# Optimization experiments

Hardware: AMD Instinct MI355X
Metric: run time of the kernel (lower is better)

Reference implementation:

```python
"""Hybrid diffusion / flow-matching backbone layer over latent tokens with parallel head groups.

Per layer (Hymba-style parallel head groups inside a Conformer-style macaron layer):
  x <- x + 1/2 * gate1 * SwiGLU_1(adaLN(RMSNorm(x)))                (half-step FFN before mixing)
  p  = adaLN(RMSNorm(x)) @ W_in                                      (one combined input projection)
       columns -> [GDN q | k | v | z | beta_f, beta_b, a_f, a_b | LRU x-branch | LRU gate-branch]
  head group A: bidirectional chunked Gated DeltaNet (4 heads x 128), centred short conv on q/k/v
  head group B: bidirectional Griffin RG-LRU (512 channels, 8 gate blocks), centred width-4 conv,
                scanned in column-major order of the latent grid
  x <- x + gate2 * concat(A, B) @ W_out                              (one output projection)
  x <- x + 1/2 * gate3 * SwiGLU_2(adaLN(RMSNorm(x)))                (half-step FFN after mixing)
Final RMSNorm.

Context tokens are an un-noised prefix passing through the same weights, modulated by c_ctx; they
only see context tokens; each latent scan starts from its direction's final context state.

Inputs:  x (BATCH, SEQ, D_MODEL), c (BATCH, D_MODEL), ctx (BATCH, CTX_LEN, D_MODEL), c_ctx (D_MODEL,)
Output:  (BATCH, SEQ, D_MODEL) latent stream.
"""
import jax, jax.numpy as jnp
from jax import lax
import numpy as np

D_MODEL = 1024
BATCH = 4
SEQ = 4096
DEPTH = 1

GRID_W = 64
CTX_LEN = 256
D_MIX = D_MODEL
GDN_WIDTH = D_MIX // 2
GDN_HEADS = 4
GDN_DK = GDN_WIDTH // GDN_HEADS
GDN_DV = GDN_WIDTH // GDN_HEADS
GDN_CHUNK = 64
CONV_W = 4
CONV_PAD_L = 2
CONV_PAD_R = 1
LRU_WIDTH = D_MIX - GDN_WIDTH
LRU_BLOCKS = 8
LRU_BW = LRU_WIDTH // LRU_BLOCKS
LRU_C = 8.0
D_FF = 2816
N_MOD = 9
FFN_RESIDUAL = 0.5
EPS = 1e-6

OFF_Z = 3 * GDN_WIDTH
OFF_BA = 4 * GDN_WIDTH
OFF_RX = OFF_BA + 4 * GDN_HEADS
OFF_RG = OFF_RX + LRU_WIDTH
IN_COLS = OFF_RG + LRU_WIDTH


def rms_norm(x, g):
    xf = x.astype(jnp.float32)
    y = xf * lax.rsqrt(jnp.mean(xf * xf, axis=-1, keepdims=True) + EPS)
    return (y * g.astype(jnp.float32)).astype(x.dtype)


def modulate(h, shift, scale):
    return h * (1.0 + scale) + shift


def adaln(cvec, w_ada, b_ada):
    m = jax.nn.silu(cvec) @ w_ada + b_ada
    return jnp.split(m[:, None, :], N_MOD, axis=-1)


def ffn_sublayer(h, mods, g, w1, w3, w2):
    shift, scale, gate = mods
    u = modulate(rms_norm(h, g), shift, scale)
    return h + FFN_RESIDUAL * gate * ((jax.nn.silu(u @ w1) * (u @ w3)) @ w2)


def centred_dwconv(x, w, b=None):
    T = x.shape[1]
    xp = jnp.pad(x, ((0, 0), (CONV_PAD_L, CONV_PAD_R), (0, 0)))
    y = xp[:, 0:T] * w[0]
    for k in range(1, CONV_W):
        y = y + xp[:, k:k + T] * w[k]
    return y if b is None else y + b


def l2norm(t):
    return t * lax.rsqrt(jnp.sum(t * t, axis=-1, keepdims=True) + EPS)


def _ident(t):
    return t


def _flip(t):
    return jnp.flip(t, axis=1)


def to_column_major(t):
    B, T, C = t.shape
    rows = T // GRID_W
    return t.reshape(B, rows, GRID_W, C).transpose(0, 2, 1, 3).reshape(B, T, C)


def from_column_major(t):
    B, T, C = t.shape
    rows = T // GRID_W
    return t.reshape(B, GRID_W, rows, C).transpose(0, 2, 1, 3).reshape(B, T, C)


def gdn_chunk_scan(q, k, v, g, beta, s0, with_output):
    """Chunked gated delta rule  S_t = e^{g_t}(I - b_t k_t k_t^T) S_{t-1} + b_t k_t v_t^T,  o_t = S_t^T q_t.
    q,k (B,T,H,DK); v (B,T,H,DV); g,beta (B,T,H); s0 (B,H,DK,DV). Returns (o or None, final state)."""
    B, T, H, DK = q.shape
    DV = v.shape[-1]
    N = T // GDN_CHUNK

    def chunks(t):
        t = t.reshape((B, N, GDN_CHUNK, H) + t.shape[3:])
        return jnp.moveaxis(t, (1, 3), (0, 2))

    qc, kc, vc, gc, bc = chunks(q), chunks(k), chunks(v), chunks(g), chunks(beta)
    gcum = jnp.cumsum(gc, axis=-1)
    idx = jnp.arange(GDN_CHUNK)
    incl = idx[:, None] >= idx[None, :]
    strict = idx[:, None] > idx[None, :]
    diff = gcum[..., :, None] - gcum[..., None, :]
    decay = jnp.exp(jnp.where(incl, diff, -jnp.inf))
    kb = kc * bc[..., None]
    kk = jnp.einsum('nbhid,nbhjd->nbhij', kb, kc)
    a_mat = jnp.where(strict, kk * decay, 0.0) + jnp.eye(GDN_CHUNK, dtype=jnp.float32)
    rhs = jnp.concatenate([vc * bc[..., None], kb * jnp.exp(gcum)[..., None]], axis=-1)
    sol = lax.linalg.triangular_solve(a_mat, rhs, left_side=True, lower=True, unit_diagonal=True)
    u, w = sol[..., :DV], sol[..., DV:]

    if with_output:
        attn = jnp.where(incl, jnp.einsum('nbhid,nbhjd->nbhij', qc, kc) * decay, 0.0)

        def step_out(s, inp):
            q_n, k_n, u_n, w_n, g_n, attn_n = inp
            v_new = u_n - jnp.einsum('bhcd,bhde->bhce', w_n, s)
            g_last = g_n[..., -1:]
            out = (jnp.einsum('bhcd,bhde->bhce', q_n * jnp.exp(g_n)[..., None], s)
                   + jnp.einsum('bhij,bhje->bhie', attn_n, v_new))
            k_dec = k_n * jnp.exp(g_last - g_n)[..., None]
            s = s * jnp.exp(g_last)[..., None] + jnp.einsum('bhcd,bhce->bhde', k_dec, v_new)
            return s, out

        s_fin, out = lax.scan(step_out, s0, (qc, kc, u, w, gcum, attn))
        out = jnp.moveaxis(out, (0, 2), (1, 3)).reshape(B, T, H, DV)
        return out, s_fin

    def step_state(s, inp):
        k_n, u_n, w_n, g_n = inp
        v_new = u_n - jnp.einsum('bhcd,bhde->bhce', w_n, s)
        g_last = g_n[..., -1:]
        k_dec = k_n * jnp.exp(g_last - g_n)[..., None]
        s = s * jnp.exp(g_last)[..., None] + jnp.einsum('bhcd,bhce->bhde', k_dec, v_new)
        return s, None

    s_fin, _ = lax.scan(step_state, s0, (kc, u, w, gcum))
    return None, s_fin


def gdn_prepare(p, conv_w, a_log, dt_bias):
    B, T, _ = p.shape
    qkv = jax.nn.silu(centred_dwconv(p[..., :OFF_Z], conv_w)).astype(jnp.float32)
    q, k, v = jnp.split(qkv, 3, axis=-1)
    q = l2norm(q.reshape(B, T, GDN_HEADS, GDN_DK)) * (GDN_DK ** -0.5)
    k = l2norm(k.reshape(B, T, GDN_HEADS, GDN_DK))
    v = v.reshape(B, T, GDN_HEADS, GDN_DV)
    z = p[..., OFF_Z:OFF_BA]
    ba = p[..., OFF_BA:OFF_RX].astype(jnp.float32).reshape(B, T, 4, GDN_HEADS)
    beta = jax.nn.sigmoid(ba[:, :, 0:2])
    g = -jnp.exp(a_log.astype(jnp.float32)) * jax.nn.softplus(ba[:, :, 2:4] + dt_bias)
    return q, k, v, z, beta, g


def gdn_gated_norm(o, z, norm_w):
    B, T = o.shape[:2]
    zf = z.astype(jnp.float32).reshape(B, T, GDN_HEADS, GDN_DV)
    y = o * lax.rsqrt(jnp.mean(o * o, axis=-1, keepdims=True) + EPS) * norm_w.astype(jnp.float32) * jax.nn.silu(zf)
    return y.reshape(B, T, GDN_WIDTH)


def gdn_group(p_lat, p_ctx, conv_w, a_log, dt_bias, norm_w, with_ctx_out):
    q_l, k_l, v_l, z_l, beta_l, g_l = gdn_prepare(p_lat, conv_w, a_log, dt_bias)
    q_c, k_c, v_c, z_c, beta_c, g_c = gdn_prepare(p_ctx, conv_w, a_log, dt_bias)
    B = p_lat.shape[0]
    o_l, o_c = None, None
    for d in range(2):
        f = _flip if d else _ident
        s0 = jnp.zeros((B, GDN_HEADS, GDN_DK, GDN_DV), jnp.float32)
        oc, s_ctx = gdn_chunk_scan(f(q_c), f(k_c), f(v_c), f(g_c[:, :, d]), f(beta_c[:, :, d]), s0, with_ctx_out)
        ol, _ = gdn_chunk_scan(f(q_l), f(k_l), f(v_l), f(g_l[:, :, d]), f(beta_l[:, :, d]), s_ctx, True)
        o_l = f(ol) if o_l is None else o_l + f(ol)
        if with_ctx_out:
            o_c = f(oc) if o_c is None else o_c + f(oc)
    y_l = gdn_gated_norm(o_l, z_l, norm_w)
    y_c = gdn_gated_norm(o_c, z_c, norm_w) if with_ctx_out else None
    return y_l, y_c


def _lin_combine(e1, e2):
    a1, b1 = e1
    a2, b2 = e2
    return a1 * a2, a2 * b1 + b2


def rglru_scan(xs, w_gate, b_gate, lam, h0, reset_first):
    """Griffin RG-LRU over axis 1. xs (B,T,C) f32; w_gate (2,NB,BW,BW) [recurrence, input];
    b_gate (2,C); lam (C,); h0 (B,C)."""
    B, T, C = xs.shape
    xg = xs.reshape(B, T, LRU_BLOCKS, LRU_BW)
    gates = jax.nn.sigmoid(jnp.einsum('btnc,gncd->gbtnd', xg, w_gate.astype(jnp.float32)).reshape(2, B, T, C)
                           + b_gate.astype(jnp.float32)[:, None, None, :])
    r, i = gates[0], gates[1]
    log_a = -LRU_C * jax.nn.softplus(-lam.astype(jnp.float32)) * r
    a = jnp.exp(log_a)
    mult = jnp.sqrt(-jnp.expm1(2.0 * log_a))
    if reset_first:
        mult = mult.at[:, 0].set(1.0)
    b = mult * (i * xs)
    a_cum, h = lax.associative_scan(_lin_combine, (a, b), axis=1)
    return h + a_cum * h0[:, None, :]


def lru_group(p_lat, p_ctx, conv_w, conv_b, w_gate, b_gate, lam, with_ctx_out):
    x_l = centred_dwconv(to_column_major(p_lat[..., OFF_RX:OFF_RG]), conv_w, conv_b).astype(jnp.float32)
    x_c = centred_dwconv(p_ctx[..., OFF_RX:OFF_RG], conv_w, conv_b).astype(jnp.float32)
    B = p_lat.shape[0]
    h_l, h_c = None, None
    for d in range(2):
        f = _flip if d else _ident
        hc = rglru_scan(f(x_c), w_gate[d], b_gate[d], lam[d], jnp.zeros((B, LRU_WIDTH), jnp.float32), True)
        hl = rglru_scan(f(x_l), w_gate[d], b_gate[d], lam[d], hc[:, -1], False)
        h_l = f(hl) if h_l is None else h_l + f(hl)
        if with_ctx_out:
            h_c = f(hc) if h_c is None else h_c + f(hc)
    y_l = from_column_major(h_l) * jax.nn.gelu(p_lat[..., OFF_RG:].astype(jnp.float32))
    y_c = h_c * jax.nn.gelu(p_ctx[..., OFF_RG:].astype(jnp.float32)) if with_ctx_out else None
    return y_l, y_c


def token_mixing(p_lat, p_ctx, w_out, gdn_conv_w, gdn_a_log, gdn_dt_bias, gdn_norm_w,
                 lru_conv_w, lru_conv_b, lru_w_gate, lru_b_gate, lru_lambda, with_ctx_out):
    dt = p_lat.dtype
    a_l, a_c = gdn_group(p_lat, p_ctx, gdn_conv_w, gdn_a_log, gdn_dt_bias, gdn_norm_w, with_ctx_out)
    b_l, b_c = lru_group(p_lat, p_ctx, lru_conv_w, lru_conv_b, lru_w_gate, lru_b_gate, lru_lambda, with_ctx_out)
    y_l = jnp.concatenate([a_l, b_l], axis=-1).astype(dt) @ w_out
    y_c = jnp.concatenate([a_c, b_c], axis=-1).astype(dt) @ w_out if with_ctx_out else None
    return y_l, y_c


def setup_inputs(seed: int = 0) -> dict:
    key = jax.random.key(seed)
    ks = jax.random.split(key, 24)
    nrm = jax.random.normal
    f32 = jnp.float32
    x = nrm(ks[0], (BATCH, SEQ, D_MODEL), f32)
    c = nrm(ks[1], (BATCH, D_MODEL), f32)
    ctx = nrm(ks[2], (BATCH, CTX_LEN, D_MODEL), f32)
    c_ctx = nrm(ks[3], (D_MODEL,), f32)
    w_ada = nrm(ks[4], (DEPTH, D_MODEL, N_MOD * D_MODEL), f32) * (0.5 * D_MODEL ** -0.5)
    b_ada = nrm(ks[5], (DEPTH, N_MOD * D_MODEL), f32) * 0.01
    norm_g = 1.0 + 0.1 * nrm(ks[6], (DEPTH, 3, D_MODEL), f32)
    ffn_w1 = nrm(ks[7], (DEPTH, 2, D_MODEL, D_FF), f32) * D_MODEL ** -0.5
    ffn_w3 = nrm(ks[8], (DEPTH, 2, D_MODEL, D_FF), f32) * D_MODEL ** -0.5
    ffn_w2 = nrm(ks[9], (DEPTH, 2, D_FF, D_MODEL), f32) * D_FF ** -0.5
    w_in = nrm(ks[10], (DEPTH, D_MODEL, IN_COLS), f32) * D_MODEL ** -0.5
    w_out = nrm(ks[11], (DEPTH, D_MIX, D_MODEL), f32) * D_MIX ** -0.5
    gdn_conv_w = nrm(ks[12], (DEPTH, CONV_W, 3 * GDN_WIDTH), f32) * CONV_W ** -0.5
    gdn_a_log = jnp.log(jax.random.uniform(ks[13], (DEPTH, 2, GDN_HEADS), f32, 1.0, 16.0))
    dt = jnp.exp(jax.random.uniform(ks[14], (DEPTH, 2, GDN_HEADS), f32, np.log(1e-3), np.log(1e-1)))
    gdn_dt_bias = dt + jnp.log(-jnp.expm1(-dt))
    gdn_norm_w = 1.0 + 0.1 * nrm(ks[15], (DEPTH, GDN_DV), f32)
    lru_conv_w = nrm(ks[16], (DEPTH, CONV_W, LRU_WIDTH), f32) * CONV_W ** -0.5
    lru_conv_b = nrm(ks[17], (DEPTH, LRU_WIDTH), f32) * 0.01
    lru_w_gate = nrm(ks[18], (DEPTH, 2, 2, LRU_BLOCKS, LRU_BW, LRU_BW), f32) * LRU_BW ** -0.5
    lru_b_gate = nrm(ks[19], (DEPTH, 2, 2, LRU_WIDTH), f32) * 0.1
    a_pow = jax.random.uniform(ks[20], (DEPTH, 2, LRU_WIDTH), f32, 0.9, 0.999) ** (1.0 / LRU_C)
    lru_lambda = jnp.log(a_pow) - jnp.log1p(-a_pow)
    final_norm_g = 1.0 + 0.1 * nrm(ks[21], (D_MODEL,), f32)
    return {"x": x, "c": c, "ctx": ctx, "c_ctx": c_ctx, "w_ada": w_ada, "b_ada": b_ada,
            "norm_g": norm_g, "ffn_w1": ffn_w1, "ffn_w3": ffn_w3, "ffn_w2": ffn_w2,
            "w_in": w_in, "w_out": w_out, "gdn_conv_w": gdn_conv_w, "gdn_a_log": gdn_a_log,
            "gdn_dt_bias": gdn_dt_bias, "gdn_norm_w": gdn_norm_w, "lru_conv_w": lru_conv_w,
            "lru_conv_b": lru_conv_b, "lru_w_gate": lru_w_gate, "lru_b_gate": lru_b_gate,
            "lru_lambda": lru_lambda, "final_norm_g": final_norm_g}


def reference(x, c, ctx, c_ctx, w_ada, b_ada, norm_g, ffn_w1, ffn_w3, ffn_w2, w_in, w_out,
              gdn_conv_w, gdn_a_log, gdn_dt_bias, gdn_norm_w, lru_conv_w, lru_conv_b,
              lru_w_gate, lru_b_gate, lru_lambda, final_norm_g):
    h_lat, h_ctx = x, ctx
    for l in range(DEPTH):
        last = l == DEPTH - 1
        m_lat = adaln(c, w_ada[l], b_ada[l])
        m_ctx = adaln(c_ctx[None, :], w_ada[l], b_ada[l])
        h_lat = ffn_sublayer(h_lat, m_lat[0:3], norm_g[l, 0], ffn_w1[l, 0], ffn_w3[l, 0], ffn_w2[l, 0])
        h_ctx = ffn_sublayer(h_ctx, m_ctx[0:3], norm_g[l, 0], ffn_w1[l, 0], ffn_w3[l, 0], ffn_w2[l, 0])
        p_lat = modulate(rms_norm(h_lat, norm_g[l, 1]), m_lat[3], m_lat[4]) @ w_in[l]
        p_ctx = modulate(rms_norm(h_ctx, norm_g[l, 1]), m_ctx[3], m_ctx[4]) @ w_in[l]
        y_lat, y_ctx = token_mixing(p_lat, p_ctx, w_out[l], gdn_conv_w[l], gdn_a_log[l], gdn_dt_bias[l],
                                    gdn_norm_w[l], lru_conv_w[l], lru_conv_b[l], lru_w_gate[l],
                                    lru_b_gate[l], lru_lambda[l], not last)
        h_lat = h_lat + m_lat[5] * y_lat
        h_lat = ffn_sublayer(h_lat, m_lat[6:9], norm_g[l, 2], ffn_w1[l, 1], ffn_w3[l, 1], ffn_w2[l, 1])
        if not last:
            h_ctx = h_ctx + m_ctx[5] * y_ctx
            h_ctx = ffn_sublayer(h_ctx, m_ctx[6:9], norm_g[l, 2], ffn_w1[l, 1], ffn_w3[l, 1], ffn_w2[l, 1])
    return rms_norm(h_lat, final_norm_g)
```

## Files before the change

kernel.hip:

```cpp
#include <hip/hip_runtime.h>
#include <hip/hip_cooperative_groups.h>
#include <cstdio>
#include <cstdint>
namespace cg = cooperative_groups;

#ifndef ONE_LAUNCH
#define ONE_LAUNCH 1
#endif

#define LAS __attribute__((address_space(3)))
typedef unsigned short bf16_t;
typedef short bf16x8 __attribute__((ext_vector_type(8)));
typedef float f32x4 __attribute__((ext_vector_type(4)));
typedef float f32x2 __attribute__((ext_vector_type(2)));
typedef unsigned u32x4 __attribute__((ext_vector_type(4)));
typedef unsigned u32x2 __attribute__((ext_vector_type(2)));

constexpr int D = 1024, NB = 4, SEQ = 4096, CTXL = 256, FF = 2816;
constexpr int M_LAT = NB * SEQ, M_CTX = NB * CTXL, M_TOT = M_LAT + M_CTX;
constexpr int NMOD = 9 * D;
constexpr int IN_COLS = 3088, NIN = 3328;
constexpr int NCH = 68;
constexpr float EPS = 1e-6f;

constexpr size_t MiB = 1u << 20;
constexpr size_t WS_MODS = 1 * MiB, WS_BA = 2 * MiB, WS_GC = 4 * MiB, WS_LSUM = 5 * MiB, WS_LCAR = 7 * MiB + MiB / 2;
constexpr size_t WS_WOUT = 10 * MiB, WS_W1B = 12 * MiB, WS_W2B = 23 * MiB;
constexpr size_t WS_PA = 29 * MiB, WS_PB = 80 * MiB, WS_HID = 29 * MiB, WS_OF = 29 * MiB, WS_OB = 45 * MiB;
constexpr size_t WS_U = 131 * MiB, WS_W1A = 165 * MiB, WS_W2A = 176 * MiB, WS_WIN = 182 * MiB, WS_H1CTX = 189 * MiB;
constexpr size_t WS_QG = 131 * MiB, WS_KG = 148 * MiB, WS_WB = 165 * MiB, WS_UB = 199 * MiB, WS_ATT = 233 * MiB, WS_MIX = 131 * MiB;
constexpr size_t WS_END = 256 * MiB;
constexpr int LDS_BYTES = 147456;

__device__ __forceinline__ unsigned f2bf(float f) { unsigned u = __builtin_bit_cast(unsigned, f); return (u + 0x7fffu + ((u >> 16) & 1u)) >> 16; }
__device__ __forceinline__ unsigned pk2(float lo, float hi) { return f2bf(lo) | (f2bf(hi) << 16); }
__device__ __forceinline__ float bf2f(unsigned h) { return __builtin_bit_cast(float, h << 16); }
__device__ __forceinline__ float wave_sum(float v) {
#pragma unroll
    for (int o = 1; o < 64; o <<= 1) v += __shfl_xor(v, o);
    return v;
}
__device__ __forceinline__ float sigmoidf_(float x) { return __builtin_amdgcn_rcpf(1.f + __expf(-x)); }
__device__ __forceinline__ float siluf_(float x) { return x * __builtin_amdgcn_rcpf(1.f + __expf(-x)); }
__device__ __forceinline__ float softplusf_(float x) { return x > 20.f ? x : log1pf(__expf(x)); }
__device__ __forceinline__ float geluf_(float x) { const float t = 0.7978845608f * (x + 0.044715f * x * x * x); return x * __builtin_amdgcn_rcpf(1.f + __expf(-2.f * t)); }
#define LDS_WAIT() asm volatile("s_waitcnt lgkmcnt(0)" ::: "memory")
#define BAR_LDS() do { asm volatile("s_waitcnt lgkmcnt(0)" ::: "memory"); __builtin_amdgcn_s_barrier(); asm volatile("" ::: "memory"); } while (0)

namespace pg8 {
constexpr int BM = 256, BK = 64, HALF = 128, HTB = HALF * BK * 2, NXCD = 8, WGM = 8;
__host__ __device__ __forceinline__ int lds_byte(int r, int c) { const int st = (r >> 4) * 2 + (c >> 5), rr = r & 15, cc = c & 31, ob = rr * 64 + cc * 2; return st * 1024 + (ob ^ (((ob >> 9) & 1) << 5)); }
__host__ __device__ __forceinline__ void stage_rc(int b, int& R, int& C) { const int st = b / 1024, sb = b % 1024, swz = sb ^ (((sb >> 9) & 1) << 5); R = (st >> 1) * 16 + swz / 64; C = (st & 1) * 32 + (swz % 64) / 2; }
struct Unit { int pm, pn; };
struct Gemm { const bf16_t* A; const bf16_t* Bt; int M, N, K; };
struct StaticOrder {
    int nM, nN, nwg, G, c;
    __device__ void init(int M, int N, int G_, int c_) { nM = M / BM; nN = N / BM; nwg = nM * nN; G = G_; c = c_; }
    __device__ bool next(int i, Unit& u) const {
        const long L = (long)i * G + c; if (L >= nwg) return false;
        int wgid = (int)L; { const int q = nwg / NXCD, r = nwg % NXCD, xcd = wgid % NXCD, off = wgid / NXCD; wgid = (xcd < r ? xcd * (q + 1) : r * (q + 1) + (xcd - r) * q) + off; }
        const int nig = WGM * nN, gid = wgid / nig, fm = gid * WGM, gsz = (nM - fm) < WGM ? (nM - fm) : WGM;
        u.pm = fm + ((wgid % nig) % gsz); u.pn = (wgid % nig) / gsz; return true;
    }
};
template <class Epi, bool ALIGN_EPI>
__device__ __forceinline__ void gemm_phase(LAS unsigned char* lds, const Gemm g, const StaticOrder& S, const Epi& E) {
    const int tid = threadIdx.x, wid = __builtin_amdgcn_readfirstlane(tid >> 6), lane = tid & 63, wr = wid >> 2, wc = wid & 3, fr = lane & 15, fq = lane >> 4;
    const int K = g.K, nt = K / BK;
    unsigned voffA[2];
#pragma unroll
    for (int i = 0; i < 2; ++i) { int R, C; stage_rc(tid * 16 + i * 8192, R, C); voffA[i] = (unsigned)(R * K + C) * 2u; }
    const size_t kstep = (size_t)(BK * 2);
    const size_t hstep = (size_t)HALF * K * 2;
    const size_t tstep = 2 * hstep;
    const unsigned ldsw = (unsigned)wid * 1024u;
    const int aoff = lds_byte(wr * 64 + fr, fq * 8), boff = lds_byte(wc * 32 + fr, fq * 8);
#define PG8_SA(b, h) (((b) * 2 + (h)) * HTB)
#define PG8_SB(b, h) ((4 + (b) * 2 + (h)) * HTB)
#define PG8_STAGE(bufoff, gbase, voff) do { _Pragma("unroll") for (int _i = 0; _i < 2; ++_i) \
        __builtin_amdgcn_global_load_lds((const unsigned*)((const char*)(gbase) + (voff)[_i]), (LAS unsigned*)(lds + (bufoff) + ldsw + _i * 8192), 16, 0, 0); } while (0)
#define PG8_LDA(dst, b, h) do { _Pragma("unroll") for (int m = 0; m < 4; ++m) _Pragma("unroll") for (int k = 0; k < 2; ++k) dst[m][k] = *(const LAS bf16x8*)(lds + PG8_SA(b, h) + aoff + m * 2048 + k * 1024); } while (0)
#define PG8_LDB(dst, b, h) do { _Pragma("unroll") for (int n = 0; n < 2; ++n) _Pragma("unroll") for (int k = 0; k < 2; ++k) dst[n][k] = *(const LAS bf16x8*)(lds + PG8_SB(b, h) + boff + n * 2048 + k * 1024); } while (0)
#define PG8_MMA(ai, bj, At, Bt) do { __builtin_amdgcn_s_setprio(1); _Pragma("unroll") for (int m = 0; m < 4; ++m) _Pragma("unroll") for (int n = 0; n < 2; ++n) _Pragma("unroll") for (int k = 0; k < 2; ++k) \
        acc[ai][bj][m][n] = __builtin_amdgcn_mfma_f32_16x16x32_bf16(Bt[n][k], At[m][k], acc[ai][bj][m][n], 0, 0, 0); __builtin_amdgcn_s_setprio(0); } while (0)
#define PG8_WAIT_V(n) asm volatile("s_waitcnt vmcnt(" #n ")" ::: "memory")
#define PG8_WAIT_L(n) asm volatile("s_waitcnt lgkmcnt(" #n ")" ::: "memory")
#define PG8_BAR __builtin_amdgcn_s_barrier()
#define PG8_SCHED __builtin_amdgcn_sched_barrier(0)
    Unit cur, nxt; int ui = 0;
    if (!S.next(0, cur)) return;
    f32x4 acc[2][2][4][2];
#pragma unroll
    for (int a = 0; a < 2; ++a)
#pragma unroll
        for (int b = 0; b < 2; ++b)
#pragma unroll
            for (int m = 0; m < 4; ++m)
#pragma unroll
                for (int n = 0; n < 2; ++n) acc[a][b][m][n] = (f32x4){0.f, 0.f, 0.f, 0.f};
    bf16x8 At[4][2], B0[2][2], B1[2][2];
    const char* cA = (const char*)g.A + (size_t)cur.pm * tstep; const char* cB = (const char*)g.Bt + (size_t)cur.pn * tstep;
    PG8_STAGE(PG8_SB(0, 0), cB, voffA); PG8_STAGE(PG8_SB(0, 1), cB + hstep, voffA); PG8_STAGE(PG8_SA(0, 0), cA, voffA); PG8_STAGE(PG8_SA(0, 1), cA + hstep, voffA);
    if (wr == 1) PG8_BAR;
    PG8_WAIT_V(2); PG8_BAR;
    PG8_STAGE(PG8_SB(1, 0), cB + kstep, voffA); PG8_STAGE(PG8_SA(1, 0), cA + kstep, voffA); PG8_STAGE(PG8_SB(1, 1), cB + hstep + kstep, voffA);
    PG8_WAIT_V(6); PG8_BAR;
    for (;;) {
        const bool has_next = S.next(ui + 1, nxt);
        const char* nA = has_next ? (const char*)g.A + (size_t)nxt.pm * tstep : cA; const char* nB = has_next ? (const char*)g.Bt + (size_t)nxt.pn * tstep : cB;
        for (int t = 0; t < nt; t += 2) {
            const bool last = (t == nt - 2);
            const char* a1 = cA + (size_t)(t + 1) * kstep;
            const char* a2 = last ? nA : cA + (size_t)(t + 2) * kstep; const char* b2 = last ? nB : cB + (size_t)(t + 2) * kstep;
            const char* a3 = a2 + kstep; const char* b3 = b2 + kstep;
            PG8_LDB(B0, 0, 0); PG8_LDB(B1, 0, 1); PG8_SCHED; PG8_LDA(At, 0, 0); PG8_STAGE(PG8_SA(1, 1), a1 + hstep, voffA);
            PG8_WAIT_V(8); PG8_WAIT_L(0); PG8_BAR; PG8_MMA(0, 0, At, B0); PG8_MMA(0, 1, At, B1); PG8_BAR; PG8_SCHED;
            PG8_LDA(At, 0, 1); PG8_STAGE(PG8_SB(0, 0), b2, voffA); PG8_STAGE(PG8_SB(0, 1), b2 + hstep, voffA); PG8_STAGE(PG8_SA(0, 0), a2, voffA);
            PG8_WAIT_V(8); PG8_WAIT_L(0); PG8_BAR; PG8_MMA(1, 0, At, B0); PG8_MMA(1, 1, At, B1); PG8_BAR; PG8_SCHED;
            PG8_LDB(B0, 1, 0); PG8_LDB(B1, 1, 1); PG8_SCHED; PG8_LDA(At, 1, 0); PG8_STAGE(PG8_SA(0, 1), a2 + hstep, voffA);
            PG8_WAIT_V(8); PG8_WAIT_L(0); PG8_BAR; PG8_MMA(0, 0, At, B0); PG8_MMA(0, 1, At, B1); PG8_BAR; PG8_SCHED;
            PG8_LDA(At, 1, 1); PG8_STAGE(PG8_SB(1, 0), b3, voffA); PG8_STAGE(PG8_SB(1, 1), b3 + hstep, voffA); PG8_STAGE(PG8_SA(1, 0), a3, voffA);
            PG8_WAIT_V(8); PG8_WAIT_L(0); PG8_BAR; PG8_MMA(1, 0, At, B0); PG8_MMA(1, 1, At, B1); PG8_BAR; PG8_SCHED;
        }
        if constexpr (ALIGN_EPI) { if (wr == 0) PG8_BAR; }
        E(acc, cur, wr, wc, fr, fq);
        if (!has_next) break;
#pragma unroll
        for (int a = 0; a < 2; ++a)
#pragma unroll
            for (int b = 0; b < 2; ++b)
#pragma unroll
                for (int m = 0; m < 4; ++m)
#pragma unroll
                    for (int n = 0; n < 2; ++n) acc[a][b][m][n] = (f32x4){0.f, 0.f, 0.f, 0.f};
        cur = nxt; cA = nA; cB = nB; ++ui;
        if constexpr (ALIGN_EPI) { if (wr == 1) PG8_BAR; }
    }
    PG8_WAIT_V(0);
    if constexpr (!ALIGN_EPI) { if (wr == 0) PG8_BAR; }
    PG8_BAR;
#undef PG8_SA
#undef PG8_SB
#undef PG8_STAGE
#undef PG8_LDA
#undef PG8_LDB
#undef PG8_MMA
#undef PG8_WAIT_V
#undef PG8_WAIT_L
#undef PG8_BAR
#undef PG8_SCHED
}

struct EpiSwiglu {
    bf16_t* H;
    __device__ __forceinline__ void operator()(const f32x4 (&acc)[2][2][4][2], const Unit& u, int wr, int wc, int fr, int fq) const {
        const int row0 = u.pm * BM + wr * 64 + fr, col0 = u.pn * 128 + wc * 32 + 4 * fq;
#pragma unroll
        for (int ai = 0; ai < 2; ++ai)
#pragma unroll
            for (int m = 0; m < 4; ++m) { bf16_t* rowp = H + (size_t)(row0 + ai * HALF + m * 16) * FF + col0;
#pragma unroll
                for (int n = 0; n < 2; ++n) { const f32x4 gt = acc[ai][0][m][n], up = acc[ai][1][m][n];
                    u32x2 w; w.x = pk2(siluf_(gt[0]) * up[0], siluf_(gt[1]) * up[1]); w.y = pk2(siluf_(gt[2]) * up[2], siluf_(gt[3]) * up[3]);
                    *(u32x2*)(rowp + n * 16) = w; } }
    }
};
struct EpiRes {
    const float* res_lat; const float* res_ctx; float* out_lat; float* out_ctx; const float* gate; float coef;
    __device__ __forceinline__ void operator()(const f32x4 (&acc)[2][2][4][2], const Unit& u, int wr, int wc, int fr, int fq) const {
        const bool isctx = u.pm >= 64; const int mr = isctx ? 4 : (u.pm >> 4);
        const int lrow0 = (isctx ? (u.pm - 64) : u.pm) * BM + wr * 64 + fr, col0 = u.pn * BM + wc * 32 + 4 * fq;
        const float* res = isctx ? res_ctx : res_lat; float* out = isctx ? out_ctx : out_lat;
        const float* gp = gate + (size_t)mr * NMOD + col0;
        f32x4 gv[2][2];
#pragma unroll
        for (int bj = 0; bj < 2; ++bj)
#pragma unroll
            for (int n = 0; n < 2; ++n) gv[bj][n] = *(const f32x4*)(gp + bj * HALF + n * 16) * coef;
#pragma unroll
        for (int ai = 0; ai < 2; ++ai)
#pragma unroll
            for (int m = 0; m < 4; ++m) { const size_t ro = (size_t)(lrow0 + ai * HALF + m * 16) * D + col0;
#pragma unroll
                for (int bj = 0; bj < 2; ++bj)
#pragma unroll
                    for (int n = 0; n < 2; ++n) { const f32x4 r = *(const f32x4*)(res + ro + bj * HALF + n * 16);
                        *(f32x4*)(out + ro + bj * HALF + n * 16) = r + gv[bj][n] * acc[ai][bj][m][n]; } }
    }
};
struct EpiIn {
    bf16_t* PA; bf16_t* PB; float* BA;
    __device__ __forceinline__ void operator()(const f32x4 (&acc)[2][2][4][2], const Unit& u, int wr, int wc, int fr, int fq) const {
        const int row0 = u.pm * BM + wr * 64 + fr;
        if (u.pn == 12) {
            if (wc == 0) {
#pragma unroll
                for (int ai = 0; ai < 2; ++ai)
#pragma unroll
                    for (int m = 0; m < 4; ++m) *(f32x4*)(BA + (size_t)(row0 + ai * HALF + m * 16) * 16 + 4 * fq) = acc[ai][0][m][0];
            }
            return;
        }
        bf16_t* base = (u.pn < 6) ? PA : PB; const int col0 = (u.pn % 6) * BM + wc * 32 + 4 * fq;
#pragma unroll
        for (int ai = 0; ai < 2; ++ai)
#pragma unroll
            for (int m = 0; m < 4; ++m) { bf16_t* rowp = base + (size_t)(row0 + ai * HALF + m * 16) * 1536 + col0;
#pragma unroll
                for (int bj = 0; bj < 2; ++bj)
#pragma unroll
                    for (int n = 0; n < 2; ++n) { const f32x4 v = acc[ai][bj][m][n]; u32x2 w; w.x = pk2(v[0], v[1]); w.y = pk2(v[2], v[3]); *(u32x2*)(rowp + bj * HALF + n * 16) = w; } }
    }
};
}

__device__ __forceinline__ void transpose_item(const float* W, int N, int k0, int src_col0, int nvalid, bf16_t* WT, int Kp, int dst_row0, float* scr, int lane) {
#pragma unroll 8
    for (int i = 0; i < 32; ++i) { const int kk = 2 * i + (lane >> 5), n = lane & 31; scr[kk * 33 + n] = (n < nvalid) ? W[(size_t)(k0 + kk) * N + src_col0 + n] : 0.f; }
    LDS_WAIT();
    const int c = lane & 7;
#pragma unroll
    for (int j = 0; j < 4; ++j) { const int n = (lane >> 3) + 8 * j; const float* s = scr + (8 * c) * 33 + n;
        u32x4 o; o.x = pk2(s[0 * 33], s[1 * 33]); o.y = pk2(s[2 * 33], s[3 * 33]); o.z = pk2(s[4 * 33], s[5 * 33]); o.w = pk2(s[6 * 33], s[7 * 33]);
        *(u32x4*)(WT + (size_t)(dst_row0 + n) * Kp + k0 + 8 * c) = o; }
    LDS_WAIT();
}

struct Ptrs {
    const float *x, *c, *ctx, *cctx, *w_ada, *b_ada, *norm_g, *w1, *w3, *w2, *w_in, *w_out, *gconv, *galog, *gdtb, *gnormw, *lconv, *lconvb, *lwg, *lbg, *llam, *fng;
    float* out; unsigned char* ws;
};

__device__ __forceinline__ void phase_prologue(const Ptrs& P, unsigned char* lds, int tid, int lane, int wave, int bid, int G) {
    float* mods = (float*)(P.ws + WS_MODS);
    {
        float* sc = (float*)lds;
        for (int i = tid; i < 5 * D; i += 512) { const int r = i >> 10, k = i & 1023; const float v = (r < 4) ? P.c[r * D + k] : P.cctx[k]; sc[i] = siluf_(v); }
        __syncthreads();
        float* red = (float*)(lds + 20480);
        for (int it = bid; it < NMOD / 64; it += G) {
            const int n0 = it * 64, cq = tid & 15, kl = tid >> 4;
            float acc[5][4];
#pragma unroll
            for (int r = 0; r < 5; ++r)
#pragma unroll
                for (int j = 0; j < 4; ++j) acc[r][j] = 0.f;
#pragma unroll 4
            for (int i = 0; i < 32; ++i) { const int k = kl + 32 * i; const f32x4 w = *(const f32x4*)(P.w_ada + (size_t)k * NMOD + n0 + 4 * cq);
#pragma unroll
                for (int r = 0; r < 5; ++r) { const float s = sc[r * D + k];
#pragma unroll
                    for (int j = 0; j < 4; ++j) acc[r][j] += s * w[j]; } }
#pragma unroll
            for (int r = 0; r < 5; ++r)
#pragma unroll
                for (int j = 0; j < 4; ++j) red[(kl * 16 + cq) * 20 + r * 4 + j] = acc[r][j];
            __syncthreads();
            if (tid < 320) { const int cq2 = tid / 20, rj = tid % 20; float s = 0.f;
                for (int k2 = 0; k2 < 32; ++k2) s += red[(k2 * 16 + cq2) * 20 + rj];
                const int r = rj >> 2, n = n0 + 4 * cq2 + (rj & 3); mods[r * NMOD + n] = s + P.b_ada[n]; }
            __syncthreads();
        }
        __syncthreads();
    }
    {
        float* scr = (float*)(lds + wave * 16384);
        const int gw = bid * 8 + wave, NGW = G * 8;
        bf16_t* W1A = (bf16_t*)(P.ws + WS_W1A); bf16_t* W2A = (bf16_t*)(P.ws + WS_W2A); bf16_t* W1B = (bf16_t*)(P.ws + WS_W1B); bf16_t* W2B = (bf16_t*)(P.ws + WS_W2B);
        bf16_t* WIN = (bf16_t*)(P.ws + WS_WIN); bf16_t* WOUT = (bf16_t*)(P.ws + WS_WOUT);
        constexpr int I_UP = 16 * 88, I_DN = 44 * 32, I_IN = 16 * 97, I_OUT = 16 * 32;
        constexpr int NITEMS = 6 * I_UP + I_IN + I_OUT;
        static_assert(I_UP == I_DN, "item counts");
        for (int it = gw; it < NITEMS; it += NGW) {
            int r = it;
            if (r < 6 * I_UP) {
                const int seg = r / I_UP; r -= seg * I_UP; const int layer = seg / 3, kind = seg % 3;
                if (kind < 2) { const int kb = r / 88, nbk = r % 88, sc0 = 32 * nbk; const float* W = (kind == 0 ? P.w1 : P.w3) + (size_t)layer * D * FF;
                    transpose_item(W, FF, 64 * kb, sc0, 32, layer ? W1B : W1A, D, 256 * (sc0 / 128) + (sc0 % 128) + (kind ? 128 : 0), scr, lane); }
                else { const int kb = r / 32, nbk = r % 32; transpose_item(P.w2 + (size_t)layer * FF * D, D, 64 * kb, 32 * nbk, 32, layer ? W2B : W2A, FF, 32 * nbk, scr, lane); }
                continue;
            }
            r -= 6 * I_UP;
            if (r < I_IN) { const int kb = r / 97, g = r % 97;
                if (g < 64) transpose_item(P.w_in, IN_COLS, 64 * kb, 32 * g, 32, WIN, D, 32 * g, scr, lane);
                else if (g < 96) transpose_item(P.w_in, IN_COLS, 64 * kb, 2064 + 32 * (g - 64), 32, WIN, D, 2048 + 32 * (g - 64), scr, lane);
                else transpose_item(P.w_in, IN_COLS, 64 * kb, 2048, 16, WIN, D, 3072, scr, lane);
                continue; }
            r -= I_IN;
            { const int kb = r / 32, nbk = r % 32; transpose_item(P.w_out, D, 64 * kb, 32 * nbk, 32, WOUT, D, 32 * nbk, scr, lane); }
        }
        u32x4* z = (u32x4*)(WIN + (size_t)3104 * D);
        for (int i = bid * 512 + tid; i < 224 * D * 2 / 16; i += G * 512) z[i] = (u32x4){0u, 0u, 0u, 0u};
    }
}

__device__ __forceinline__ void phase_norm_mod(const float* src_lat, const float* src_ctx, int nrows, const float* g, const float* mods, int shift_idx, int scale_idx, bf16_t* U, int gw, int NGW, int lane) {
    for (int m = gw; m < nrows; m += NGW) {
        const float* xrow = (m < M_LAT) ? src_lat + (size_t)m * D : src_ctx + (size_t)(m - M_LAT) * D;
        const int mr = (m < M_LAT) ? (m >> 12) : 4;
        const float* sh = mods + (size_t)mr * NMOD + shift_idx * D; const float* sc = mods + (size_t)mr * NMOD + scale_idx * D;
        f32x4 v[4]; float ss = 0.f;
#pragma unroll
        for (int j = 0; j < 4; ++j) { v[j] = *(const f32x4*)(xrow + 4 * lane + 256 * j); ss += (v[j][0] * v[j][0] + v[j][1] * v[j][1]) + (v[j][2] * v[j][2] + v[j][3] * v[j][3]); }
        const float rstd = rsqrtf(wave_sum(ss) * (1.f / D) + EPS);
#pragma unroll
        for (int j = 0; j < 4; ++j) { const int col = 4 * lane + 256 * j;
            const f32x4 gv = *(const f32x4*)(g + col), sv = *(const f32x4*)(sc + col), hv = *(const f32x4*)(sh + col);
            const f32x4 y = v[j] * rstd * gv * (sv + 1.f) + hv;
            u32x2 w; w.x = pk2(y[0], y[1]); w.y = pk2(y[2], y[3]); *(u32x2*)(U + (size_t)m * D + col) = w; }
    }
}

constexpr int KP = 132;
__device__ __attribute__((noinline)) void gdn_solve(const LAS float* src, const LAS float* scl, const LAS float* A, bf16_t* dst, int base, int stride) {
    float x[64];
#pragma unroll
    for (int i = 0; i < 64; ++i) x[i] = 0.f;
#pragma unroll
    for (int i = 0; i < 64; ++i) {
        float s0 = src[base + i * stride] * scl[i], s1 = 0.f, s2 = 0.f, s3 = 0.f;
#pragma unroll
        for (int j4 = 0; j4 < (i + 3) / 4; ++j4) { const f32x4 av = *(const LAS f32x4*)(A + i * 64 + 4 * j4);
            s0 -= av[0] * x[4 * j4]; s1 -= av[1] * x[4 * j4 + 1]; s2 -= av[2] * x[4 * j4 + 2]; s3 -= av[3] * x[4 * j4 + 3]; }
        x[i] = (s0 + s1) + (s2 + s3);
        dst[i * 128] = (bf16_t)f2bf(x[i]);
    }
}
__device__ __forceinline__ void gdn_prep_item(const Ptrs& P, unsigned char* lds, int item, int tid, int lane, int wave) {
    const int b = item / (4 * NCH), h = (item / NCH) & 3, cn = item % NCH;
    const bool isctx = cn < 4; const int cl = isctx ? cn : cn - 4, L = isctx ? CTXL : SEQ;
    const int rowbase = isctx ? M_LAT + b * CTXL : b * SEQ;
    const bf16_t* PA = (const bf16_t*)(P.ws + WS_PA); const float* BA = (const float*)(P.ws + WS_BA);
    int lo_ = 0; asm volatile("" : "+v"(lo_));
    float* KF = (float*)(lds + lo_); float* QF = (float*)(lds + lo_ + 33792); float* VF = (float*)(lds + lo_ + 67584);
    float* KKN = (float*)(lds + lo_ + 101376); float* QKN = (float*)(lds + lo_ + 118016);
    float* GS = (float*)(lds + lo_ + 134656);
    float* RB = GS + 128;
    float* RBE = GS + 256;
    float* AD = QF;
    {
        const int c = tid & 127, tg = tid >> 7;
#pragma unroll
        for (int mat = 0; mat < 3; ++mat) {
            const int ch = mat * 512 + h * 128 + c;
            const float w0 = P.gconv[ch], w1 = P.gconv[1536 + ch], w2 = P.gconv[2 * 1536 + ch], w3 = P.gconv[3 * 1536 + ch];
            const int t0 = cl * 64 + tg * 16;
            const bf16_t* src = PA + (size_t)rowbase * 1536 + ch;
            float xm2 = (t0 - 2 >= 0) ? bf2f(src[(size_t)(t0 - 2) * 1536]) : 0.f;
            float xm1 = (t0 - 1 >= 0) ? bf2f(src[(size_t)(t0 - 1) * 1536]) : 0.f;
            float x0 = bf2f(src[(size_t)t0 * 1536]);
            float* dst = (mat == 0 ? QF : (mat == 1 ? KF : VF)) + (tg * 16) * KP + c;
#pragma unroll 4
            for (int i = 0; i < 16; ++i) { const int t = t0 + i; const float xp1 = (t + 1 < L) ? bf2f(src[(size_t)(t + 1) * 1536]) : 0.f;
                const float y = w0 * xm2 + w1 * xm1 + w2 * x0 + w3 * xp1; dst[i * KP] = siluf_(y); xm2 = xm1; xm1 = x0; x0 = xp1; }
        }
    }
    if (tid < 128) {
        const int d = tid >> 6, i = lane, r = d ? 63 - i : i;
        const float* ba = BA + (size_t)(rowbase + cl * 64 + r) * 16;
        const float beta = sigmoidf_(ba[d * 4 + h]);
        float gg = -__expf(P.galog[d * 4 + h]) * softplusf_(ba[(2 + d) * 4 + h] + P.gdtb[d * 4 + h]);
#pragma unroll
        for (int o = 1; o < 64; o <<= 1) { const float t = __shfl_up(gg, o); if (lane >= o) gg += t; }
        GS[d * 64 + i] = gg; RB[d * 64 + i] = beta; RBE[d * 64 + i] = beta * __expf(gg);
        ((float*)(P.ws + WS_GC))[((size_t)((d * 4 + b) * 4 + h) * NCH + cn) * 64 + i] = gg;
    }
    __syncthreads();
    {
        bf16_t* QG = (bf16_t*)(P.ws + WS_QG) + ((size_t)((b * 4 + h) * NCH + cn) * 64) * 128;
        bf16_t* KG = (bf16_t*)(P.ws + WS_KG) + ((size_t)((b * 4 + h) * NCH + cn) * 64) * 128;
#pragma unroll
        for (int tt = 0; tt < 8; ++tt) { const int tok = wave * 8 + tt;
            f32x2 q = *(f32x2*)(QF + tok * KP + 2 * lane), k = *(f32x2*)(KF + tok * KP + 2 * lane);
            const float sq = wave_sum(q[0] * q[0] + q[1] * q[1]), sk = wave_sum(k[0] * k[0] + k[1] * k[1]);
            q = q * (rsqrtf(sq + EPS) * 0.08838834764831845f); k = k * rsqrtf(sk + EPS);
            *(f32x2*)(QF + tok * KP + 2 * lane) = q; *(f32x2*)(KF + tok * KP + 2 * lane) = k;
            *(unsigned*)(QG + tok * 128 + 2 * lane) = pk2(q[0], q[1]); *(unsigned*)(KG + tok * 128 + 2 * lane) = pk2(k[0], k[1]); }
    }
    __syncthreads();
    {
        const int tp = tid & 255, ti = tp >> 4, tj = tp & 15; const float* X = (tid < 256) ? KF : QF; float* OUT = (tid < 256) ? KKN : QKN;
        float acc[4][4];
#pragma unroll
        for (int a = 0; a < 4; ++a)
#pragma unroll
            for (int c = 0; c < 4; ++c) acc[a][c] = 0.f;
#pragma unroll 2
        for (int kq = 0; kq < 32; ++kq) {
            f32x4 av[4], bv[4];
#pragma unroll
            for (int a = 0; a < 4; ++a) { av[a] = *(const f32x4*)(X + (ti + 16 * a) * KP + 4 * kq); bv[a] = *(const f32x4*)(KF + (tj + 16 * a) * KP + 4 * kq); }
#pragma unroll
            for (int a = 0; a < 4; ++a)
#pragma unroll
                for (int c = 0; c < 4; ++c) acc[a][c] += (av[a][0] * bv[c][0] + av[a][1] * bv[c][1]) + (av[a][2] * bv[c][2] + av[a][3] * bv[c][3]);
        }
#pragma unroll
        for (int a = 0; a < 4; ++a)
#pragma unroll
            for (int c = 0; c < 4; ++c) OUT[(ti + 16 * a) * 65 + tj + 16 * c] = acc[a][c];
    }
    __syncthreads();
    {
        const int d = tid >> 8, tp = tid & 255;
        bf16_t* ATT = (bf16_t*)(P.ws + WS_ATT) + ((size_t)((d * 4 + b) * 4 + h) * NCH + cn) * 4096;
#pragma unroll 4
        for (int e = 0; e < 16; ++e) { const int idx = tp + 256 * e, i = idx >> 6, j = idx & 63, ri = d ? 63 - i : i, rj = d ? 63 - j : j;
            const float dec = (i >= j) ? __expf(GS[d * 64 + i] - GS[d * 64 + j]) : 0.f;
            AD[d * 4096 + idx] = (i > j) ? RB[d * 64 + i] * KKN[ri * 65 + rj] * dec : 0.f;
            ATT[idx] = (bf16_t)f2bf(QKN[ri * 65 + rj] * dec); }
    }
    __syncthreads();
    {
        const int d = tid >> 8, c = tid & 255;
        const float* src = (c < 128) ? VF + c : KF + (c - 128); const float* scl = ((c < 128) ? RB : RBE) + d * 64;
        bf16_t* dst = (bf16_t*)(P.ws + (c < 128 ? WS_UB : WS_WB)) + ((size_t)((d * 4 + b) * 4 + h) * NCH + cn) * 64 * 128 + (c & 127);
        int sb_ = d ? 63 * KP : 0, ss_ = d ? -KP : KP; asm volatile("" : "+v"(sb_), "+v"(ss_));
        gdn_solve((const LAS float*)src, (const LAS float*)scl, (const LAS float*)(AD + d * 4096), dst, sb_, ss_);
    }
    __syncthreads();
}

__device__ __forceinline__ int chunk_of(int d, int s) { return d ? (s < 4 ? 3 - s : 67 - (s - 4)) : s; }
constexpr int TP = 272, AP = 144;
__device__ __forceinline__ bf16x8 ldfrag(const unsigned char* base, int row, int pitch, int kbyte) { return *(const bf16x8*)(base + row * pitch + kbyte); }
__device__ __forceinline__ void gdn_scan_item(const Ptrs& P, unsigned char* lds, int item, int tid, int lane, int wave) {
    const int chain = item & 31, slice = item >> 5, d = chain >> 4, b = (chain >> 2) & 3, h = chain & 3, e0 = slice * 32;
    unsigned char* Wl = lds; unsigned char* Ql = lds + 17408; unsigned char* Kl = lds + 34816; unsigned char* ATl = lds + 52224;
    unsigned char* St = lds + 61440; unsigned char* Vt = lds + 70144; unsigned char* Vdt = lds + 74752; float* gcs = (float*)(lds + 79360);
    const bf16_t* WBp = (const bf16_t*)(P.ws + WS_WB) + (size_t)((d * 4 + b) * 4 + h) * NCH * 8192;
    const bf16_t* UBp = (const bf16_t*)(P.ws + WS_UB) + (size_t)((d * 4 + b) * 4 + h) * NCH * 8192;
    const bf16_t* ATp = (const bf16_t*)(P.ws + WS_ATT) + (size_t)((d * 4 + b) * 4 + h) * NCH * 4096;
    const float* GCp = (const float*)(P.ws + WS_GC) + (size_t)((d * 4 + b) * 4 + h) * NCH * 64;
    const bf16_t* QGp = (const bf16_t*)(P.ws + WS_QG) + (size_t)(b * 4 + h) * NCH * 8192;
    const bf16_t* KGp = (const bf16_t*)(P.ws + WS_KG) + (size_t)(b * 4 + h) * NCH * 8192;
    bf16_t* Op = (bf16_t*)(P.ws + (d ? WS_OB : WS_OF));
    const int fr = lane & 15, fq = lane >> 4, mt = wave & 3, nt = wave >> 2;
    for (int i = tid; i < 8704 / 4; i += 512) ((unsigned*)St)[i] = 0u;
    f32x4 Sacc[2] = {(f32x4){0.f, 0.f, 0.f, 0.f}, (f32x4){0.f, 0.f, 0.f, 0.f}};
    u32x4 rw[2], rq[2], rk[2], ra; float rg = 0.f; bf16_t ru[4];
#define SCAN_PREFETCH(s_) do { const int cn_ = chunk_of(d, s_); \
        const u32x4* w4 = (const u32x4*)(WBp + (size_t)cn_ * 8192); const u32x4* q4 = (const u32x4*)(QGp + (size_t)cn_ * 8192); const u32x4* k4 = (const u32x4*)(KGp + (size_t)cn_ * 8192); \
        rw[0] = w4[tid]; rw[1] = w4[tid + 512]; rq[0] = q4[tid]; rq[1] = q4[tid + 512]; rk[0] = k4[tid]; rk[1] = k4[tid + 512]; \
        ra = ((const u32x4*)(ATp + (size_t)cn_ * 4096))[tid]; if (tid < 64) rg = GCp[cn_ * 64 + tid]; \
        { const bf16_t* up_ = UBp + (size_t)cn_ * 8192 + (mt * 16 + fq * 4) * 128 + e0 + nt * 16 + fr; ru[0] = up_[0]; ru[1] = up_[128]; ru[2] = up_[256]; ru[3] = up_[384]; } } while (0)
    SCAN_PREFETCH(0);
    for (int s = 0; s < NCH; ++s) {
        const int cn = chunk_of(d, s); const bool lat = cn >= 4;
#pragma unroll
        for (int i = 0; i < 2; ++i) { const int idx = tid + 512 * i, row = idx >> 4, cc = idx & 15;
            *(u32x4*)(Wl + row * TP + cc * 16) = rw[i]; *(u32x4*)(Ql + row * TP + cc * 16) = rq[i]; *(u32x4*)(Kl + row * TP + cc * 16) = rk[i]; }
        *(u32x4*)(ATl + (tid >> 3) * AP + (tid & 7) * 16) = ra;
        if (tid < 64) gcs[tid] = rg;
        float uv[4];
#pragma unroll
        for (int jj = 0; jj < 4; ++jj) uv[jj] = bf2f(ru[jj]);
        BAR_LDS();
        if (s + 1 < NCH) SCAN_PREFETCH(s + 1);
        const float glast = gcs[63];
        f32x4 acc_a = (f32x4){0.f, 0.f, 0.f, 0.f}, acc_b = (f32x4){0.f, 0.f, 0.f, 0.f};
        { const int qrow = d ? 63 - (mt * 16 + fr) : (mt * 16 + fr);
#pragma unroll
          for (int ks = 0; ks < 4; ++ks) { const bf16x8 bs = ldfrag(St, nt * 16 + fr, TP, ks * 64 + fq * 16);
              const bf16x8 aw = ldfrag(Wl, mt * 16 + fr, TP, ks * 64 + fq * 16);
              acc_a = __builtin_amdgcn_mfma_f32_16x16x32_bf16(aw, bs, acc_a, 0, 0, 0);
              if (lat) { const bf16x8 aq = ldfrag(Ql, qrow, TP, ks * 64 + fq * 16); acc_b = __builtin_amdgcn_mfma_f32_16x16x32_bf16(aq, bs, acc_b, 0, 0, 0); } } }
        { float vn[4], vd[4];
#pragma unroll
          for (int jj = 0; jj < 4; ++jj) { const float gi = gcs[mt * 16 + fq * 4 + jj]; vn[jj] = uv[jj] - acc_a[jj]; vd[jj] = vn[jj] * __expf(glast - gi); acc_b[jj] *= __expf(gi); }
          u32x2 w; w.x = pk2(vn[0], vn[1]); w.y = pk2(vn[2], vn[3]); *(u32x2*)(Vt + (nt * 16 + fr) * AP + (mt * 16 + fq * 4) * 2) = w;
          w.x = pk2(vd[0], vd[1]); w.y = pk2(vd[2], vd[3]); *(u32x2*)(Vdt + (nt * 16 + fr) * AP + (mt * 16 + fq * 4) * 2) = w; }
        BAR_LDS();
        if (lat) {
#pragma unroll
            for (int ks = 0; ks < 2; ++ks) { const bf16x8 aa = ldfrag(ATl, mt * 16 + fr, AP, ks * 64 + fq * 16); const bf16x8 bv = ldfrag(Vt, nt * 16 + fr, AP, ks * 64 + fq * 16);
                acc_b = __builtin_amdgcn_mfma_f32_16x16x32_bf16(aa, bv, acc_b, 0, 0, 0); }
            bf16_t* op = Op + (size_t)(b * SEQ + (cn - 4) * 64) * 512 + h * 128 + e0 + nt * 16 + fr;
#pragma unroll
            for (int jj = 0; jj < 4; ++jj) { const int i = mt * 16 + fq * 4 + jj, tok = d ? 63 - i : i; op[(size_t)tok * 512] = (bf16_t)f2bf(acc_b[jj]); }
        }
        { const float eg = __expf(glast);
          bf16x8 ak[2];
#pragma unroll
          for (int ks = 0; ks < 2; ++ks)
#pragma unroll
              for (int jj = 0; jj < 8; ++jj) { const int i = ks * 32 + fq * 8 + jj, row = d ? 63 - i : i; ak[ks][jj] = (short)*(const bf16_t*)(Kl + row * TP + (16 * wave + fr) * 2); }
#pragma unroll
          for (int n2 = 0; n2 < 2; ++n2) { f32x4 a = Sacc[n2] * eg;
#pragma unroll
              for (int ks = 0; ks < 2; ++ks) { const bf16x8 bv = ldfrag(Vdt, n2 * 16 + fr, AP, ks * 64 + fq * 16); a = __builtin_amdgcn_mfma_f32_16x16x32_bf16(ak[ks], bv, a, 0, 0, 0); }
              Sacc[n2] = a;
              u32x2 w; w.x = pk2(a[0], a[1]); w.y = pk2(a[2], a[3]); *(u32x2*)(St + (n2 * 16 + fr) * TP + (16 * wave + fq * 4) * 2) = w; } }
        BAR_LDS();
    }
#undef SCAN_PREFETCH
}

__device__ __forceinline__ void gdn_prep_phase(const Ptrs& P, unsigned char* lds, int tid, int lane, int wave, int bid, int G) {
    const bf16_t* PA = (const bf16_t*)(P.ws + WS_PA); const float* BA = (const float*)(P.ws + WS_BA);
    unsigned char* RAW = lds;
    float* QF = (float*)lds;
    unsigned char* Kb = lds + 33792;
    unsigned char* ATs = lds;
    float* AD = (float*)(lds + 18432);
    float* KF = (float*)(lds + 51456); float* VF = (float*)(lds + 85248);
    unsigned char* Qb = lds + 119040;
    float* GS = (float*)(lds + 136448); float* RB = GS + 128; float* RBE = GS + 256;
    const int fr = lane & 15, fq = lane >> 4;
    u32x4 pr[7]; float pba0 = 0.f, pba1 = 0.f;
#define PREP_DECODE(it_, b_, h_, cn_) const int b_ = (it_) / (4 * NCH), h_ = ((it_) / NCH) & 3, cn_ = (it_) % NCH;
#define PREP_PREFETCH(it_) do { PREP_DECODE(it_, pb_, ph_, pcn_) const bool pctx_ = pcn_ < 4; const int pcl_ = pctx_ ? pcn_ : pcn_ - 4, pL_ = pctx_ ? CTXL : SEQ, prb_ = pctx_ ? M_LAT + pb_ * CTXL : pb_ * SEQ; \
        _Pragma("unroll") for (int e_ = 0; e_ < 7; ++e_) { const int q_ = tid + 512 * e_, mat_ = q_ / 1072, rem_ = q_ - mat_ * 1072, row_ = rem_ >> 4, t_ = pcl_ * 64 - 2 + row_; \
            pr[e_] = (q_ < 3216 && t_ >= 0 && t_ < pL_) ? *(const u32x4*)(PA + (size_t)(prb_ + t_) * 1536 + mat_ * 512 + ph_ * 128 + (rem_ & 15) * 8) : (u32x4){0u, 0u, 0u, 0u}; } \
        if (tid < 128) { const int d_ = tid >> 6, r_ = d_ ? 63 - lane : lane; const float* ba_ = BA + (size_t)(prb_ + pcl_ * 64 + r_) * 16; pba0 = ba_[d_ * 4 + ph_]; pba1 = ba_[(2 + d_) * 4 + ph_]; } } while (0)
    if (bid < NB * 4 * NCH) PREP_PREFETCH(bid);
    for (int it = bid; it < NB * 4 * NCH; it += G) {
        PREP_DECODE(it, b, h, cn)
        int lo_ = 0; asm volatile("" : "+v"(lo_));
        const int c = tid & 127, tg = tid >> 7;
        float cw[3][4];
#pragma unroll
        for (int mat = 0; mat < 3; ++mat)
#pragma unroll
            for (int k = 0; k < 4; ++k) cw[mat][k] = P.gconv[k * 1536 + mat * 512 + h * 128 + c];
#pragma unroll
        for (int e = 0; e < 7; ++e) { const int q = tid + 512 * e; if (q < 3216) { const int mat = q / 1072, rem = q - mat * 1072; *(u32x4*)(RAW + lo_ + (mat * 67 + (rem >> 4)) * 256 + (rem & 15) * 16) = pr[e]; } }
        const float ba0 = pba0, ba1 = pba1;
        BAR_LDS();
        if (it + G < NB * 4 * NCH) PREP_PREFETCH(it + G);
        if (tid < 128) {
            const int d = tid >> 6, i = lane;
            const float beta = sigmoidf_(ba0);
            float gg = -__expf(P.galog[d * 4 + h]) * softplusf_(ba1 + P.gdtb[d * 4 + h]);
#pragma unroll
            for (int o = 1; o < 64; o <<= 1) { const float t = __shfl_up(gg, o); if (lane >= o) gg += t; }
            GS[lo_ + d * 64 + i] = gg; RB[lo_ + d * 64 + i] = beta; RBE[lo_ + d * 64 + i] = beta * __expf(gg);
            ((float*)(P.ws + WS_GC))[((size_t)((d * 4 + b) * 4 + h) * NCH + cn) * 64 + i] = gg;
        }
        float yq[16];
        {
#pragma unroll
            for (int mat = 0; mat < 3; ++mat) {
                const bf16_t* rp = (const bf16_t*)(RAW + lo_ + (mat * 67 + tg * 16) * 256) + c;
                float xm2 = bf2f(rp[0]), xm1 = bf2f(rp[128]), x0 = bf2f(rp[256]);
#pragma unroll
                for (int i = 0; i < 16; ++i) { const float xp1 = bf2f(rp[(i + 3) * 128]);
                    const float y = siluf_(cw[mat][0] * xm2 + cw[mat][1] * xm1 + cw[mat][2] * x0 + cw[mat][3] * xp1);
                    if (mat == 0) yq[i] = y; else if (mat == 1) KF[lo_ + (tg * 16 + i) * KP + c] = y; else VF[lo_ + (tg * 16 + i) * KP + c] = y;
                    xm2 = xm1; xm1 = x0; x0 = xp1; }
            }
        }
        BAR_LDS();
#pragma unroll
        for (int i = 0; i < 16; ++i) QF[lo_ + (tg * 16 + i) * KP + c] = yq[i];
        BAR_LDS();
        {
            bf16_t* QG = (bf16_t*)(P.ws + WS_QG) + ((size_t)((b * 4 + h) * NCH + cn) * 64) * 128;
            bf16_t* KG = (bf16_t*)(P.ws + WS_KG) + ((size_t)((b * 4 + h) * NCH + cn) * 64) * 128;
#pragma unroll
            for (int tt = 0; tt < 8; ++tt) { const int tok = wave * 8 + tt;
                f32x2 q = *(f32x2*)(QF + lo_ + tok * KP + 2 * lane), k = *(f32x2*)(KF + lo_ + tok * KP + 2 * lane);
                const float sq = wave_sum(q[0] * q[0] + q[1] * q[1]), sk = wave_sum(k[0] * k[0] + k[1] * k[1]);
                q = q * (rsqrtf(sq + EPS) * 0.08838834764831845f); k = k * rsqrtf(sk + EPS);
                *(f32x2*)(KF + lo_ + tok * KP + 2 * lane) = k;
                const unsigned qp = pk2(q[0], q[1]), kp = pk2(k[0], k[1]);
                *(unsigned*)(Qb + lo_ + tok * TP + 4 * lane) = qp; *(unsigned*)(Kb + lo_ + tok * TP + 4 * lane) = kp;
                *(unsigned*)(QG + tok * 128 + 2 * lane) = qp; *(unsigned*)(KG + tok * 128 + 2 * lane) = kp; }
        }
        BAR_LDS();
        const int mi = wave & 3, njp = wave >> 2;
        f32x4 ckk[2], cqk[2];
        ckk[0] = ckk[1] = cqk[0] = cqk[1] = (f32x4){0.f, 0.f, 0.f, 0.f};
#pragma unroll
        for (int ks = 0; ks < 4; ++ks) { const bf16x8 aK = ldfrag(Kb + lo_, mi * 16 + fr, TP, ks * 64 + fq * 16), aQ = ldfrag(Qb + lo_, mi * 16 + fr, TP, ks * 64 + fq * 16);
#pragma unroll
            for (int n2 = 0; n2 < 2; ++n2) { const bf16x8 bK = ldfrag(Kb + lo_, (njp * 2 + n2) * 16 + fr, TP, ks * 64 + fq * 16);
                ckk[n2] = __builtin_amdgcn_mfma_f32_16x16x32_bf16(aK, bK, ckk[n2], 0, 0, 0); cqk[n2] = __builtin_amdgcn_mfma_f32_16x16x32_bf16(aQ, bK, cqk[n2], 0, 0, 0); } }
        BAR_LDS();
#pragma unroll
        for (int n2 = 0; n2 < 2; ++n2)
#pragma unroll
            for (int jj = 0; jj < 4; ++jj) { const int r = mi * 16 + fq * 4 + jj, sc = (njp * 2 + n2) * 16 + fr;
                const float e0 = __expf(GS[lo_ + r] - GS[lo_ + sc]), e1 = __expf(GS[lo_ + 64 + 63 - r] - GS[lo_ + 64 + 63 - sc]);
                const float kkv = ckk[n2][jj], qkv = cqk[n2][jj];
                AD[lo_ + r * 64 + sc] = (r > sc) ? RB[lo_ + r] * kkv * e0 : 0.f;
                AD[lo_ + 4096 + (63 - r) * 64 + (63 - sc)] = (r < sc) ? RB[lo_ + 64 + 63 - r] * kkv * e1 : 0.f;
                *(bf16_t*)(ATs + lo_ + r * 144 + sc * 2) = (bf16_t)f2bf((r >= sc) ? qkv * e0 : 0.f);
                *(bf16_t*)(ATs + lo_ + 9216 + (63 - r) * 144 + (63 - sc) * 2) = (bf16_t)f2bf((r <= sc) ? qkv * e1 : 0.f); }
        BAR_LDS();
#pragma unroll
        for (int e = 0; e < 2; ++e) { const int idx = tid + 512 * e, d = idx >> 9, row = (idx >> 3) & 63, cc = idx & 7;
            bf16_t* ATT = (bf16_t*)(P.ws + WS_ATT) + ((size_t)((d * 4 + b) * 4 + h) * NCH + cn) * 4096;
            *(u32x4*)(ATT + row * 64 + cc * 8) = *(const u32x4*)(ATs + lo_ + d * 9216 + row * 144 + cc * 16); }
        {
            const int d = tid >> 8, cc = tid & 255;
            const float* src = (cc < 128) ? VF + lo_ + cc : KF + lo_ + (cc - 128); const float* scl = ((cc < 128) ? RB : RBE) + lo_ + d * 64;
            bf16_t* dst = (bf16_t*)(P.ws + (cc < 128 ? WS_UB : WS_WB)) + ((size_t)((d * 4 + b) * 4 + h) * NCH + cn) * 64 * 128 + (cc & 127);
            int sb_ = d ? 63 * KP : 0, ss_ = d ? -KP : KP; asm volatile("" : "+v"(sb_), "+v"(ss_));
            gdn_solve((const LAS float*)src, (const LAS float*)scl, (const LAS float*)(AD + lo_ + d * 4096), dst, sb_, ss_);
        }
        BAR_LDS();
    }
#undef PREP_DECODE
#undef PREP_PREFETCH
}

template <int MODE>
__device__ __forceinline__ void lru_item(const Ptrs& P, unsigned char* lds, int b, int cn, int nb, int tid, int lane, int wave) {
    const bool isctx = cn < 4; const int cl = isctx ? cn : cn - 4, L = isctx ? CTXL : SEQ, s0 = cl * 64;
    const bf16_t* PB = (const bf16_t*)(P.ws + WS_PB);
    float* xin = (float*)lds;
    float* xT = (float*)(lds + 17408);
    float* wg = (float*)(lds + 34816);
    f32x2* seg = (f32x2*)(lds + 100352);
#define rowof(s_) (isctx ? (size_t)(M_LAT + b * CTXL + (s_)) : (size_t)(b * SEQ + ((s_) & 63) * 64 + ((s_) >> 6)))
    for (int idx = tid; idx < 67 * 64; idx += 512) { const int si = idx >> 6, c = idx & 63, s = s0 - 2 + si;
        xin[idx] = (s >= 0 && s < L) ? bf2f(PB[rowof(s) * 1536 + 512 + nb * 64 + c]) : 0.f; }
    for (int idx = tid; idx < 4 * 4096; idx += 512) { const int dg = idx >> 12; wg[idx] = P.lwg[((size_t)dg * 8 + nb) * 4096 + (idx & 4095)]; }
    __syncthreads();
    { const int c = tid & 63, ig = tid >> 6, ch = nb * 64 + c;
      const float w0 = P.lconv[ch], w1 = P.lconv[512 + ch], w2 = P.lconv[1024 + ch], w3 = P.lconv[1536 + ch], bias = P.lconvb[ch];
#pragma unroll
      for (int ii = 0; ii < 8; ++ii) { const int i = ig * 8 + ii; xT[c * 68 + i] = bias + w0 * xin[i * 64 + c] + w1 * xin[(i + 1) * 64 + c] + w2 * xin[(i + 2) * 64 + c] + w3 * xin[(i + 3) * 64 + c]; } }
    __syncthreads();
    const int co = tid & 63, ig = tid >> 6, ch = nb * 64 + co;
    float acc[4][8];
#pragma unroll
    for (int q = 0; q < 4; ++q)
#pragma unroll
        for (int ii = 0; ii < 8; ++ii) acc[q][ii] = 0.f;
#pragma unroll 4
    for (int ci = 0; ci < 64; ++ci) { const f32x4 xa = *(const f32x4*)(xT + ci * 68 + ig * 8), xb = *(const f32x4*)(xT + ci * 68 + ig * 8 + 4);
        float wv[4];
#pragma unroll
        for (int q = 0; q < 4; ++q) wv[q] = wg[q * 4096 + ci * 64 + co];
#pragma unroll
        for (int q = 0; q < 4; ++q) {
#pragma unroll
            for (int ii = 0; ii < 4; ++ii) { acc[q][ii] += wv[q] * xa[ii]; acc[q][ii + 4] += wv[q] * xb[ii]; } } }
    float av[2][8], bv[2][8];
#pragma unroll
    for (int d = 0; d < 2; ++d) { const float bgr = P.lbg[(d * 2 + 0) * 512 + ch], bgi = P.lbg[(d * 2 + 1) * 512 + ch], sp = softplusf_(-P.llam[d * 512 + ch]);
#pragma unroll
        for (int ii = 0; ii < 8; ++ii) { const int i = ig * 8 + ii; const float xv = xT[co * 68 + i];
            const float r = sigmoidf_(acc[d * 2][ii] + bgr), ing = sigmoidf_(acc[d * 2 + 1][ii] + bgi), la = -8.f * sp * r;
            float mult = sqrtf(-expm1f(2.f * la));
            if (isctx && ((d == 0 && cn == 0 && i == 0) || (d == 1 && cn == 3 && i == 63))) mult = 1.f;
            av[d][ii] = __expf(la); bv[d][ii] = mult * ing * xv; } }
    { float A0 = 1.f, B0 = 0.f, A1 = 1.f, B1 = 0.f;
#pragma unroll
      for (int ii = 0; ii < 8; ++ii) { B0 = av[0][ii] * B0 + bv[0][ii]; A0 *= av[0][ii]; B1 = av[1][7 - ii] * B1 + bv[1][7 - ii]; A1 *= av[1][7 - ii]; }
      seg[(ig * 2 + 0) * 64 + co] = (f32x2){A0, B0}; seg[(ig * 2 + 1) * 64 + co] = (f32x2){A1, B1}; }
    __syncthreads();
    if constexpr (MODE == 0) {
        if (tid < 128) { const int d = tid >> 6; float At = 1.f, Bt = 0.f;
#pragma unroll
            for (int k = 0; k < 8; ++k) { const int sg = d ? 7 - k : k; const f32x2 v = seg[(sg * 2 + d) * 64 + co]; Bt = v[0] * Bt + v[1]; At *= v[0]; }
            ((f32x2*)(P.ws + WS_LSUM))[((size_t)(b * 2 + d) * NCH + cn) * 512 + ch] = (f32x2){At, Bt}; }
    } else {
        const float* CAR = (const float*)(P.ws + WS_LCAR);
        float hf = CAR[((size_t)(b * 2 + 0) * NCH + cn) * 512 + ch], hb = CAR[((size_t)(b * 2 + 1) * NCH + cn) * 512 + ch];
        for (int k = 0; k < ig; ++k) { const f32x2 v = seg[(k * 2 + 0) * 64 + co]; hf = v[0] * hf + v[1]; }
        for (int k = 7; k > ig; --k) { const f32x2 v = seg[(k * 2 + 1) * 64 + co]; hb = v[0] * hb + v[1]; }
        float o[8];
#pragma unroll
        for (int ii = 0; ii < 8; ++ii) { hf = av[0][ii] * hf + bv[0][ii]; o[ii] = hf; }
#pragma unroll
        for (int ii = 7; ii >= 0; --ii) { hb = av[1][ii] * hb + bv[1][ii]; o[ii] += hb; }
        bf16_t* MIX = (bf16_t*)(P.ws + WS_MIX);
#pragma unroll
        for (int ii = 0; ii < 8; ++ii) { const size_t row = rowof(s0 + ig * 8 + ii); const float gt = bf2f(PB[row * 1536 + 1024 + ch]);
            MIX[row * D + 512 + ch] = (bf16_t)f2bf(o[ii] * geluf_(gt)); }
    }
    __syncthreads();
#undef rowof
}
template <int MODE>
__device__ __forceinline__ void lru_phase(const Ptrs& P, unsigned char* lds, int tid, int lane, int wave, int nb, int slot, int nslots) {
    const bf16_t* PB = (const bf16_t*)(P.ws + WS_PB);
    unsigned char* Wt = lds;
    float* xin = (float*)(lds + 36864);
    unsigned char* xb = lds + 54016;
    float* xc = (float*)(lds + 63232);
    f32x2* seg = (f32x2*)(lds + 80640);
    unsigned char* gtl = lds + 97024;
    unsigned char* otl = lds + 106240;
    for (int idx = tid; idx < 4 * 4096; idx += 512) { const int dg = idx >> 12, ci = (idx >> 6) & 63, co = idx & 63;
        *(bf16_t*)(Wt + dg * 9216 + co * 144 + ci * 2) = (bf16_t)f2bf(P.lwg[((size_t)dg * 8 + nb) * 4096 + (idx & 4095)]); }
    const int fr = lane & 15, fq = lane >> 4, nt = wave & 3, mh = wave >> 2;
    const int cch = nb * 64 + (tid & 63);
    const float cw0 = P.lconv[cch], cw1 = P.lconv[512 + cch], cw2 = P.lconv[1024 + cch], cw3 = P.lconv[1536 + cch], cbias = P.lconvb[cch];
    const int co = nt * 16 + fr, ch = nb * 64 + co;
    float bgr[2], bgi[2], sp[2];
#pragma unroll
    for (int d = 0; d < 2; ++d) { bgr[d] = P.lbg[(d * 2 + 0) * 512 + ch]; bgi[d] = P.lbg[(d * 2 + 1) * 512 + ch]; sp[d] = -8.f * softplusf_(-P.llam[d * 512 + ch]); }
    const int nitems = (MODE == 0) ? NB * NCH : NB * 64;
    u32x4 px[2], pg; px[0] = px[1] = pg = (u32x4){0u, 0u, 0u, 0u};
#define LRU_DECODE(j_, b_, cn_) const int b_ = (MODE == 0) ? (j_) / NCH : (j_) >> 6; const int cn_ = (MODE == 0) ? (j_) % NCH : 4 + ((j_) & 63);
#define LRU_ROW(b_, cn_, s_) ((cn_) < 4 ? (size_t)(M_LAT + (b_) * CTXL + (s_)) : (size_t)((b_) * SEQ + ((s_) & 63) * 64 + ((s_) >> 6)))
#define LRU_PREFETCH(j_) do { LRU_DECODE(j_, pb_, pcn_) const int pL_ = pcn_ < 4 ? CTXL : SEQ, ps0_ = (pcn_ < 4 ? pcn_ : pcn_ - 4) * 64; \
        _Pragma("unroll") for (int e_ = 0; e_ < 2; ++e_) { const int q_ = tid + 512 * e_, si_ = q_ >> 3, s_ = ps0_ - 2 + si_; \
            px[e_] = (q_ < 536 && s_ >= 0 && s_ < pL_) ? *(const u32x4*)(PB + LRU_ROW(pb_, pcn_, s_) * 1536 + 512 + nb * 64 + (q_ & 7) * 8) : (u32x4){0u, 0u, 0u, 0u}; } \
        if (MODE == 1) { const int i_ = tid >> 3; pg = *(const u32x4*)(PB + LRU_ROW(pb_, pcn_, ps0_ + i_) * 1536 + 1024 + nb * 64 + (tid & 7) * 8); } } while (0)
    if (slot < nitems) LRU_PREFETCH(slot);
    BAR_LDS();
    for (int j = slot; j < nitems; j += nslots) {
        LRU_DECODE(j, b, cn)
        const bool isctx = cn < 4; const int s0 = (isctx ? cn : cn - 4) * 64;
#pragma unroll
        for (int e = 0; e < 2; ++e) { const int q = tid + 512 * e; if (q < 536) { float* dst = xin + (q >> 3) * 64 + (q & 7) * 8;
#pragma unroll
            for (int k = 0; k < 4; ++k) { dst[2 * k] = bf2f(px[e][k] & 0xffffu); dst[2 * k + 1] = bf2f(px[e][k] >> 16); } } }
        if (MODE == 1) *(u32x4*)(gtl + (tid >> 3) * 144 + (tid & 7) * 16) = pg;
        BAR_LDS();
        if (j + nslots < nitems) LRU_PREFETCH(j + nslots);
        { const int c = tid & 63, ig = tid >> 6;
#pragma unroll
          for (int ii = 0; ii < 8; ++ii) { const int i = ig * 8 + ii; const float v = cbias + cw0 * xin[i * 64 + c] + cw1 * xin[(i + 1) * 64 + c] + cw2 * xin[(i + 2) * 64 + c] + cw3 * xin[(i + 3) * 64 + c];
              xc[i * 68 + c] = v; *(bf16_t*)(xb + i * 144 + c * 2) = (bf16_t)f2bf(v); } }
        BAR_LDS();
        f32x4 acc[2][4];
#pragma unroll
        for (int m2 = 0; m2 < 2; ++m2)
#pragma unroll
            for (int dg = 0; dg < 4; ++dg) acc[m2][dg] = (f32x4){0.f, 0.f, 0.f, 0.f};
#pragma unroll
        for (int ks = 0; ks < 2; ++ks) { bf16x8 af[2];
#pragma unroll
            for (int m2 = 0; m2 < 2; ++m2) af[m2] = ldfrag(xb, (mh * 2 + m2) * 16 + fr, 144, ks * 64 + fq * 16);
#pragma unroll
            for (int dg = 0; dg < 4; ++dg) { const bf16x8 bfr = ldfrag(Wt + dg * 9216, nt * 16 + fr, 144, ks * 64 + fq * 16);
#pragma unroll
                for (int m2 = 0; m2 < 2; ++m2) acc[m2][dg] = __builtin_amdgcn_mfma_f32_16x16x32_bf16(af[m2], bfr, acc[m2][dg], 0, 0, 0); } }
        float av[2][2][4], bv[2][2][4];
#pragma unroll
        for (int m2 = 0; m2 < 2; ++m2)
#pragma unroll
            for (int jj = 0; jj < 4; ++jj) { const int i = (mh * 2 + m2) * 16 + fq * 4 + jj; const float xv = xc[i * 68 + co];
#pragma unroll
                for (int d = 0; d < 2; ++d) { const float r = sigmoidf_(acc[m2][d * 2][jj] + bgr[d]), ing = sigmoidf_(acc[m2][d * 2 + 1][jj] + bgi[d]), la = sp[d] * r;
                    const float aa = __expf(la);
                    float mult = __builtin_amdgcn_sqrtf(fmaxf(1.f - aa * aa, 0.f));
                    if (isctx && ((d == 0 && cn == 0 && i == 0) || (d == 1 && cn == 3 && i == 63))) mult = 1.f;
                    av[d][m2][jj] = aa; bv[d][m2][jj] = mult * ing * xv; } }
#pragma unroll
        for (int m2 = 0; m2 < 2; ++m2) { const int sg = (mh * 2 + m2) * 4 + fq; float A0 = 1.f, B0 = 0.f, A1 = 1.f, B1 = 0.f;
#pragma unroll
            for (int jj = 0; jj < 4; ++jj) { B0 = av[0][m2][jj] * B0 + bv[0][m2][jj]; A0 *= av[0][m2][jj]; B1 = av[1][m2][3 - jj] * B1 + bv[1][m2][3 - jj]; A1 *= av[1][m2][3 - jj]; }
            seg[(sg * 2 + 0) * 64 + co] = (f32x2){A0, B0}; seg[(sg * 2 + 1) * 64 + co] = (f32x2){A1, B1}; }
        BAR_LDS();
        if constexpr (MODE == 0) {
            if (tid < 128) { const int d = tid >> 6, c2 = tid & 63; float At = 1.f, Bt = 0.f;
#pragma unroll
                for (int k = 0; k < 16; ++k) { const int sg = d ? 15 - k : k; const f32x2 v = seg[(sg * 2 + d) * 64 + c2]; Bt = v[0] * Bt + v[1]; At *= v[0]; }
                ((f32x2*)(P.ws + WS_LSUM))[((size_t)(b * 2 + d) * NCH + cn) * 512 + nb * 64 + c2] = (f32x2){At, Bt}; }
        } else {
            const float* CAR = (const float*)(P.ws + WS_LCAR);
            float hf = CAR[((size_t)(b * 2 + 0) * NCH + cn) * 512 + ch], hb = CAR[((size_t)(b * 2 + 1) * NCH + cn) * 512 + ch];
            const int sg0 = (mh * 2) * 4 + fq;
            for (int k = 0; k < sg0; ++k) { const f32x2 v = seg[(k * 2 + 0) * 64 + co]; hf = v[0] * hf + v[1]; }
            for (int k = 15; k > sg0 + 4; --k) { const f32x2 v = seg[(k * 2 + 1) * 64 + co]; hb = v[0] * hb + v[1]; }
            float o[2][4];
#pragma unroll
            for (int jj = 0; jj < 4; ++jj) { hf = av[0][0][jj] * hf + bv[0][0][jj]; o[0][jj] = hf; }
#pragma unroll
            for (int k = 1; k < 4; ++k) { const f32x2 v = seg[((sg0 + k) * 2 + 0) * 64 + co]; hf = v[0] * hf + v[1]; }
#pragma unroll
            for (int jj = 0; jj < 4; ++jj) { hf = av[0][1][jj] * hf + bv[0][1][jj]; o[1][jj] = hf; }
#pragma unroll
            for (int jj = 3; jj >= 0; --jj) { hb = av[1][1][jj] * hb + bv[1][1][jj]; o[1][jj] += hb; }
#pragma unroll
            for (int k = 3; k >= 1; --k) { const f32x2 v = seg[((sg0 + k) * 2 + 1) * 64 + co]; hb = v[0] * hb + v[1]; }
#pragma unroll
            for (int jj = 3; jj >= 0; --jj) { hb = av[1][0][jj] * hb + bv[1][0][jj]; o[0][jj] += hb; }
#pragma unroll
            for (int m2 = 0; m2 < 2; ++m2)
#pragma unroll
                for (int jj = 0; jj < 4; ++jj) { const int i = (mh * 2 + m2) * 16 + fq * 4 + jj; const float gt = bf2f(*(const bf16_t*)(gtl + i * 144 + co * 2));
                    *(bf16_t*)(otl + i * 144 + co * 2) = (bf16_t)f2bf(o[m2][jj] * geluf_(gt)); }
            BAR_LDS();
            { const int i = tid >> 3; bf16_t* PBw = (bf16_t*)(P.ws + WS_PB);
              *(u32x4*)(PBw + LRU_ROW(b, cn, s0 + i) * 1536 + 1024 + nb * 64 + (tid & 7) * 8) = *(const u32x4*)(otl + i * 144 + (tid & 7) * 16); }
        }
        BAR_LDS();
    }
#undef LRU_DECODE
#undef LRU_ROW
#undef LRU_PREFETCH
}
__device__ __forceinline__ void lru_carry(const Ptrs& P, int gt) {
    const int b = gt >> 10, d = (gt >> 9) & 1, ch = gt & 511;
    const f32x2* SUM = (const f32x2*)(P.ws + WS_LSUM) + (size_t)(b * 2 + d) * NCH * 512 + ch; float* CAR = (float*)(P.ws + WS_LCAR) + (size_t)(b * 2 + d) * NCH * 512 + ch;
    float carry = 0.f;
    for (int s0 = 0; s0 < NCH; s0 += 17) {
        f32x2 v[17];
#pragma unroll
        for (int k = 0; k < 17; ++k) v[k] = SUM[(size_t)chunk_of(d, s0 + k) * 512];
#pragma unroll
        for (int k = 0; k < 17; ++k) { CAR[(size_t)chunk_of(d, s0 + k) * 512] = carry; carry = v[k][0] * carry + v[k][1]; }
    }
}

__device__ __forceinline__ void gdn_combine(const Ptrs& P, int gw, int NGW, int lane) {
    const bf16_t* OF = (const bf16_t*)(P.ws + WS_OF); const bf16_t* OB = (const bf16_t*)(P.ws + WS_OB); const bf16_t* PB = (const bf16_t*)(P.ws + WS_PB); bf16_t* MIX = (bf16_t*)(P.ws + WS_MIX);
    float nw[8];
#pragma unroll
    for (int j = 0; j < 8; ++j) nw[j] = P.gnormw[(lane * 8 + j) & 127];
    for (int m = gw; m < M_LAT; m += NGW) {
        const u32x4 a = *(const u32x4*)(OF + (size_t)m * 512 + lane * 8), c = *(const u32x4*)(OB + (size_t)m * 512 + lane * 8), z = *(const u32x4*)(PB + (size_t)m * 1536 + lane * 8);
        float o[8], zz[8]; float ss = 0.f;
#pragma unroll
        for (int j = 0; j < 4; ++j) { o[2 * j] = bf2f(a[j] & 0xffffu) + bf2f(c[j] & 0xffffu); o[2 * j + 1] = bf2f(a[j] >> 16) + bf2f(c[j] >> 16); zz[2 * j] = bf2f(z[j] & 0xffffu); zz[2 * j + 1] = bf2f(z[j] >> 16); }
#pragma unroll
        for (int j = 0; j < 8; ++j) ss += o[j] * o[j];
        ss += __shfl_xor(ss, 1); ss += __shfl_xor(ss, 2); ss += __shfl_xor(ss, 4); ss += __shfl_xor(ss, 8);
        const float rs = rsqrtf(ss * (1.f / 128.f) + EPS);
        u32x4 w;
        w.x = pk2(o[0] * rs * nw[0] * siluf_(zz[0]), o[1] * rs * nw[1] * siluf_(zz[1])); w.y = pk2(o[2] * rs * nw[2] * siluf_(zz[2]), o[3] * rs * nw[3] * siluf_(zz[3]));
        w.z = pk2(o[4] * rs * nw[4] * siluf_(zz[4]), o[5] * rs * nw[5] * siluf_(zz[5])); w.w = pk2(o[6] * rs * nw[6] * siluf_(zz[6]), o[7] * rs * nw[7] * siluf_(zz[7]));
        *(u32x4*)(MIX + (size_t)m * D + lane * 8) = w;
        *(u32x4*)(MIX + (size_t)m * D + 512 + lane * 8) = *(const u32x4*)(PB + (size_t)m * 1536 + 1024 + lane * 8);
    }
}

#define RLX_AGENT __ATOMIC_RELAXED, __HIP_MEMORY_SCOPE_AGENT
#define XB_TMO      128
#define XB_XCNT(j)  (256  + 64 * (j))
#define XB_XSUB(j)  (1280 + 64 * (j))
#define XB_XGEN(j)  (2304 + 64 * (j))
#define XB_TOP      3328
#define XB_TOPGEN   3392
#define XCD_BAR_WORDS 3456
#define XB_SPIN_CAP (1u << 18)

__device__ __forceinline__ unsigned xb_ld(unsigned* p)              { return __hip_atomic_load(p, __ATOMIC_RELAXED, __HIP_MEMORY_SCOPE_AGENT); }
__device__ __forceinline__ unsigned xb_add(unsigned* p, unsigned v) { return __hip_atomic_fetch_add(p, v, __ATOMIC_RELAXED, __HIP_MEMORY_SCOPE_AGENT); }
__device__ __forceinline__ unsigned xb_xcc_id() { return (unsigned)__builtin_amdgcn_s_getreg((3 << 11) | 20) & 0xFu; }
#define XB_SPIN(cond, bar) do { unsigned _sp = 0; while (cond) { __builtin_amdgcn_s_sleep(1); \
    if ((++_sp & 255u) == 0u) { if (xb_ld(&(bar)[XB_TMO])) break; if (_sp > XB_SPIN_CAP) { atomicAdd(&(bar)[XB_TMO], 1u); break; } } } } while (0)

struct XcdBarrier {
    unsigned* bar; unsigned x;
    volatile LAS unsigned* st;
};

__device__ __forceinline__ XcdBarrier xcd_barrier_post(unsigned* bar, volatile LAS unsigned* st) {
    XcdBarrier b; b.bar = bar; b.x = xb_xcc_id(); b.st = st;
    if (threadIdx.x == 0) (void)xb_add(&bar[XB_XCNT(b.x)], 1u);
    return b;
}
__device__ __forceinline__ void xcd_barrier_complete(unsigned* bar, unsigned x, unsigned& nloc, unsigned& nx) {
    const unsigned G = gridDim.x * gridDim.y * gridDim.z;
    unsigned sum, cnt, mine, sp = 0u;
    for (;;) {
        sum = 0u; cnt = 0u; mine = 0u;
#pragma unroll
        for (unsigned j = 0; j < 16; ++j) { const unsigned c = xb_ld(&bar[XB_XCNT(j)]); sum += c; cnt += (c > 0u) ? 1u : 0u; mine = (j == x) ? c : mine; }
        if (sum == G) break;
        __builtin_amdgcn_s_sleep(1);
        if ((++sp & 255u) == 0u) { if (xb_ld(&bar[XB_TMO])) break; if (sp > XB_SPIN_CAP) { atomicAdd(&bar[XB_TMO], 1u); break; } }
    }
    nloc = mine > 0u ? mine : 1u; nx = cnt > 0u ? cnt : 1u;
}

__device__ __forceinline__ void xcd_barrier(const XcdBarrier& b) {
    asm volatile("s_waitcnt vmcnt(0)" ::: "memory");
    __syncthreads();
    if (threadIdx.x == 0) {
        unsigned* bar = b.bar;
        __builtin_amdgcn_s_waitcnt(0);
        unsigned nloc = b.st[0], nx = b.st[1];
        if (nloc == 0u) { xcd_barrier_complete(bar, b.x, nloc, nx); b.st[0] = nloc; b.st[1] = nx; }
        const unsigned old = xb_add(&bar[XB_XSUB(b.x)], 1u);
        const unsigned gen = old / nloc;
        if (old + 1u == (gen + 1u) * nloc) {
            __builtin_amdgcn_fence(__ATOMIC_RELEASE, "agent");
            asm volatile("s_waitcnt vmcnt(0)" ::: "memory");
            const unsigned og = xb_add(&bar[XB_TOP], 1u);
            const unsigned tg = og / nx;
            if (og + 1u == (tg + 1u) * nx) xb_add(&bar[XB_TOPGEN], 1u);
            else XB_SPIN(xb_ld(&bar[XB_TOPGEN]) == tg, bar);
            __builtin_amdgcn_fence(__ATOMIC_ACQUIRE, "agent");
            xb_add(&bar[XB_XGEN(b.x)], 1u);
            asm volatile("s_waitcnt vmcnt(0)" ::: "memory");
        } else {
            XB_SPIN(xb_ld(&bar[XB_XGEN(b.x)]) == gen, bar);
            __builtin_amdgcn_fence(__ATOMIC_ACQUIRE, "agent");
            asm volatile("s_waitcnt vmcnt(0)" ::: "memory");
        }
    }
    __syncthreads();
}


__device__ __forceinline__ void sub_barrier(unsigned* cnt, unsigned target) {
    asm volatile("s_waitcnt vmcnt(0)" ::: "memory");
    __syncthreads();
    if (threadIdx.x == 0) {
        __builtin_amdgcn_fence(__ATOMIC_RELEASE, "agent");
        asm volatile("s_waitcnt vmcnt(0)" ::: "memory");
        (void)__hip_atomic_fetch_add(cnt, 1u, __ATOMIC_RELAXED, __HIP_MEMORY_SCOPE_AGENT);
        unsigned sp = 0u;
        while (__hip_atomic_load(cnt, __ATOMIC_RELAXED, __HIP_MEMORY_SCOPE_AGENT) < target) { __builtin_amdgcn_s_sleep(1); if (++sp > (1u << 22)) break; }
        __builtin_amdgcn_fence(__ATOMIC_ACQUIRE, "agent");
        asm volatile("s_waitcnt vmcnt(0)" ::: "memory");
    }
    __syncthreads();
}

struct Args { const float* in[22]; float* out; unsigned char* ws; int ph_lo, ph_hi; };
constexpr int N_PHASES = 14;

__global__ void __launch_bounds__(512, 2) fwd_kernel(Args args) {
    extern __shared__ __attribute__((aligned(16))) unsigned char lds[];
    const int tid = threadIdx.x, lane = tid & 63, wave = __builtin_amdgcn_readfirstlane(tid >> 6);
    const int G = gridDim.x, bid = blockIdx.x, gw = bid * 8 + wave, NGW = G * 8;
    Ptrs P;
    P.x = args.in[0]; P.c = args.in[1]; P.ctx = args.in[2]; P.cctx = args.in[3]; P.w_ada = args.in[4]; P.b_ada = args.in[5]; P.norm_g = args.in[6];
    P.w1 = args.in[7]; P.w3 = args.in[8]; P.w2 = args.in[9]; P.w_in = args.in[10]; P.w_out = args.in[11]; P.gconv = args.in[12]; P.galog = args.in[13]; P.gdtb = args.in[14];
    P.gnormw = args.in[15]; P.lconv = args.in[16]; P.lconvb = args.in[17]; P.lwg = args.in[18]; P.lbg = args.in[19]; P.llam = args.in[20]; P.fng = args.in[21];
    P.out = args.out; P.ws = args.ws;
    unsigned char* ws = args.ws;
    const float* mods = (const float*)(ws + WS_MODS);
    bf16_t* U = (bf16_t*)(ws + WS_U); bf16_t* HID = (bf16_t*)(ws + WS_HID); float* H1CTX = (float*)(ws + WS_H1CTX);
    LAS unsigned char* ldsl = (LAS unsigned char*)lds;
    const int lo = args.ph_lo, hi = args.ph_hi;
#ifndef REP_MASK
#define REP_MASK 0
#endif
#ifndef SKIP_MASK
#define SKIP_MASK 0
#endif
#define IN(k) (!((SKIP_MASK >> (k)) & 1) && lo <= (k) && (k) < hi)
#define SEAM(k) do { if (IN(k) && IN((k) + 1)) { xcd_barrier(bar); } } while (0)
    volatile LAS unsigned* MISC = (volatile LAS unsigned*)(ldsl + LDS_BYTES - 64);
    if (tid == 0) { MISC[0] = 0u; MISC[1] = 0u; }
    __syncthreads();
    XcdBarrier bar = xcd_barrier_post((unsigned*)ws + 4096, MISC);

    if (hi > N_PHASES) cg::this_grid().sync();
    if (IN(0)) for (int rep_ = 0; rep_ < 1 + ((REP_MASK >> 0) & 1); ++rep_) { if (rep_) __syncthreads(); phase_prologue(P, lds, tid, lane, wave, bid, G); } SEAM(0);
    if (IN(1)) for (int rep_ = 0; rep_ < 1 + ((REP_MASK >> 1) & 1); ++rep_) { if (rep_) __syncthreads(); phase_norm_mod(P.x, P.ctx, M_TOT, P.norm_g, mods, 0, 1, U, gw, NGW, lane); } SEAM(1);
    if (IN(2)) for (int rep_ = 0; rep_ < 1 + ((REP_MASK >> 2) & 1); ++rep_) { if (rep_) __syncthreads(); pg8::Gemm g{U, (const bf16_t*)(ws + WS_W1A), M_TOT, 2 * FF, D}; pg8::StaticOrder S; S.init(M_TOT, 2 * FF, G, bid); pg8::EpiSwiglu E{HID};
        pg8::gemm_phase<pg8::EpiSwiglu, true>(ldsl, g, S, E); } SEAM(2);
    if (IN(3)) for (int rep_ = 0; rep_ < 1 + ((REP_MASK >> 3) & 1); ++rep_) { if (rep_) __syncthreads(); pg8::Gemm g{HID, (const bf16_t*)(ws + WS_W2A), M_TOT, D, FF}; pg8::StaticOrder S; S.init(M_TOT, D, G, bid);
        pg8::EpiRes E{P.x, P.ctx, P.out, H1CTX, mods + 2 * D, 0.5f}; pg8::gemm_phase<pg8::EpiRes, true>(ldsl, g, S, E); } SEAM(3);
    if (IN(4)) for (int rep_ = 0; rep_ < 1 + ((REP_MASK >> 4) & 1); ++rep_) { if (rep_) __syncthreads(); phase_norm_mod(P.out, H1CTX, M_TOT, P.norm_g + D, mods, 3, 4, U, gw, NGW, lane); } SEAM(4);
    if (IN(5)) for (int rep_ = 0; rep_ < 1 + ((REP_MASK >> 5) & 1); ++rep_) { if (rep_) __syncthreads(); pg8::Gemm g{U, (const bf16_t*)(ws + WS_WIN), M_TOT, NIN, D}; pg8::StaticOrder S; S.init(M_TOT, NIN, G, bid);
        pg8::EpiIn E{(bf16_t*)(ws + WS_PA), (bf16_t*)(ws + WS_PB), (float*)(ws + WS_BA)}; pg8::gemm_phase<pg8::EpiIn, true>(ldsl, g, S, E); } SEAM(5);
    if (IN(6)) for (int rep_ = 0; rep_ < 1 + ((REP_MASK >> 6) & 1); ++rep_) { if (rep_) __syncthreads();
        gdn_prep_phase(P, lds, tid, lane, wave, bid, G);
    } SEAM(6);
    if (IN(7)) for (int rep_ = 0; rep_ < 1 + ((REP_MASK >> 7) & 1); ++rep_) { if (rep_) __syncthreads();
        if (bid < 128) { gdn_scan_item(P, lds, bid, tid, lane, wave); }
        else {
            unsigned* cnt = (unsigned*)ws + 8192;
            const int nb = bid & 7, slot = (bid - 128) >> 3;
            lru_phase<0>(P, lds, tid, lane, wave, nb, slot, 16);
            sub_barrier(cnt, 128u);
            if (slot == 0) lru_carry(P, nb * 512 + tid);
            sub_barrier(cnt + 64, 128u);
            lru_phase<1>(P, lds, tid, lane, wave, nb, slot, 16);
        }
    } SEAM(7);
    if (IN(8)) for (int rep_ = 0; rep_ < 1 + ((REP_MASK >> 8) & 1); ++rep_) { if (rep_) __syncthreads();
        gdn_combine(P, gw, NGW, lane);
    } SEAM(8);
    if (IN(9)) for (int rep_ = 0; rep_ < 1 + ((REP_MASK >> 9) & 1); ++rep_) { if (rep_) __syncthreads(); pg8::Gemm g{(const bf16_t*)(ws + WS_MIX), (const bf16_t*)(ws + WS_WOUT), M_LAT, D, D}; pg8::StaticOrder S; S.init(M_LAT, D, G, bid);
        pg8::EpiRes E{P.out, P.out, P.out, P.out, mods + 5 * D, 1.0f}; pg8::gemm_phase<pg8::EpiRes, true>(ldsl, g, S, E); } SEAM(9);
    if (IN(10)) for (int rep_ = 0; rep_ < 1 + ((REP_MASK >> 10) & 1); ++rep_) { if (rep_) __syncthreads(); phase_norm_mod(P.out, P.out, M_LAT, P.norm_g + 2 * D, mods, 6, 7, U, gw, NGW, lane); } SEAM(10);
    if (IN(11)) for (int rep_ = 0; rep_ < 1 + ((REP_MASK >> 11) & 1); ++rep_) { if (rep_) __syncthreads(); pg8::Gemm g{U, (const bf16_t*)(ws + WS_W1B), M_LAT, 2 * FF, D}; pg8::StaticOrder S; S.init(M_LAT, 2 * FF, G, bid); pg8::EpiSwiglu E{HID};
        pg8::gemm_phase<pg8::EpiSwiglu, true>(ldsl, g, S, E); } SEAM(11);
    if (IN(12)) for (int rep_ = 0; rep_ < 1 + ((REP_MASK >> 12) & 1); ++rep_) { if (rep_) __syncthreads(); pg8::Gemm g{HID, (const bf16_t*)(ws + WS_W2B), M_LAT, D, FF}; pg8::StaticOrder S; S.init(M_LAT, D, G, bid);
        pg8::EpiRes E{P.out, P.out, P.out, P.out, mods + 8 * D, 0.5f}; pg8::gemm_phase<pg8::EpiRes, true>(ldsl, g, S, E); } SEAM(12);
    if (IN(13)) for (int rep_ = 0; rep_ < 1 + ((REP_MASK >> 13) & 1); ++rep_) { if (rep_) __syncthreads();
        for (int m = gw; m < M_LAT; m += NGW) { float* row = P.out + (size_t)m * D; f32x4 v[4]; float ss = 0.f;
#pragma unroll
            for (int j = 0; j < 4; ++j) { v[j] = *(const f32x4*)(row + 4 * lane + 256 * j); ss += (v[j][0] * v[j][0] + v[j][1] * v[j][1]) + (v[j][2] * v[j][2] + v[j][3] * v[j][3]); }
            const float rstd = rsqrtf(wave_sum(ss) * (1.f / D) + EPS);
#pragma unroll
            for (int j = 0; j < 4; ++j) { const f32x4 gv = *(const f32x4*)(P.fng + 4 * lane + 256 * j); *(f32x4*)(row + 4 * lane + 256 * j) = v[j] * rstd * gv; } }
    }
#undef IN
#undef SEAM
}

extern "C" void kernel_launch(void* const* d_in, const int* in_sizes, int n_in, void* d_out, int out_size, void* d_ws, size_t ws_size, hipStream_t stream) {
    static int grid = 0;
    if (grid == 0) {
        if (n_in != 22 || out_size != M_LAT * D || ws_size < WS_END) { fprintf(stderr, "kernel_launch: unexpected shapes (n_in %d, out %d, ws %zu)\n", n_in, out_size, ws_size); grid = -1; return; }
        int dev = 0, cus = 0, per_cu = 0;
        hipGetDevice(&dev); hipDeviceGetAttribute(&cus, hipDeviceAttributeMultiprocessorCount, dev);
        if (hipFuncSetAttribute((const void*)fwd_kernel, hipFuncAttributeMaxDynamicSharedMemorySize, LDS_BYTES) != hipSuccess) { fprintf(stderr, "kernel_launch: hipFuncSetAttribute failed\n"); grid = -1; return; }
        if (hipOccupancyMaxActiveBlocksPerMultiprocessor(&per_cu, (const void*)fwd_kernel, 512, LDS_BYTES) != hipSuccess || per_cu < 1) { fprintf(stderr, "kernel_launch: occupancy query gives %d\n", per_cu); per_cu = 1; }
        (void)hipGetLastError();
        grid = 256;
        if (cus * per_cu < 256) { fprintf(stderr, "kernel_launch: device too small (%d x %d)\n", cus, per_cu); grid = -1; return; }
        fprintf(stderr, "kernel_launch: grid %d (cus %d, per_cu %d)\n", grid, cus, per_cu);
    }
    if (grid < 0) return;
    Args a{};
    for (int i = 0; i < 22; ++i) a.in[i] = (const float*)d_in[i];
    a.out = (float*)d_out; a.ws = (unsigned char*)d_ws;
    if (hipMemsetAsync(d_ws, 0, 65536, stream) != hipSuccess) { fprintf(stderr, "kernel_launch: memset failed\n"); return; }
#if ONE_LAUNCH
    a.ph_lo = 0; a.ph_hi = N_PHASES;
    void* kargs[] = {&a};
    hipError_t e = hipLaunchCooperativeKernel((const void*)fwd_kernel, dim3(grid), dim3(512), kargs, LDS_BYTES, stream);
    if (e != hipSuccess) fprintf(stderr, "kernel_launch: cooperative launch failed: %s\n", hipGetErrorString(e));
#else
    for (int p = 0; p < N_PHASES; ++p) { a.ph_lo = p; a.ph_hi = p + 1; hipLaunchKernelGGL(fwd_kernel, dim3(grid), dim3(512), LDS_BYTES, stream, a); }
#endif
}
```

Baseline: 1.291 ms.

## Split-K context down-projection, overlap weight conversion, MFMA-based GDN chunk solve

The prologue now converts only the first-FFN weights. The remaining weight transposes (second FFN, W_in, W_out) move into phase 3, where they run on the blocks that are not doing the context down-projection GEMM. That context GEMM is split-K over 32 blocks and writes two partial sums, which are added when the next norm reads them. The GDN chunk-local triangular solve is also replaced: the old scalar forward substitution becomes diagonal-block inverses plus MFMA-based blocked substitution in bf16. These changes aim to shorten the serial prologue and the solve, but the solve now runs in bf16 and the LDS layout changes, which adds precision and correctness risk.

```diff
diff --git a/kernel.hip b/kernel.hip
--- a/kernel.hip
+++ b/kernel.hip
@@ -27,7 +27,7 @@
 constexpr size_t WS_MODS = 1 * MiB, WS_BA = 2 * MiB, WS_GC = 4 * MiB, WS_LSUM = 5 * MiB, WS_LCAR = 7 * MiB + MiB / 2;
 constexpr size_t WS_WOUT = 10 * MiB, WS_W1B = 12 * MiB, WS_W2B = 23 * MiB;
 constexpr size_t WS_PA = 29 * MiB, WS_PB = 80 * MiB, WS_HID = 29 * MiB, WS_OF = 29 * MiB, WS_OB = 45 * MiB;
-constexpr size_t WS_U = 131 * MiB, WS_W1A = 165 * MiB, WS_W2A = 176 * MiB, WS_WIN = 182 * MiB, WS_H1CTX = 189 * MiB;
+constexpr size_t WS_U = 131 * MiB, WS_W1A = 165 * MiB, WS_W2A = 176 * MiB, WS_WIN = 182 * MiB, WS_H1CTX = 189 * MiB, WS_H1CTX2 = 193 * MiB;
 constexpr size_t WS_QG = 131 * MiB, WS_KG = 148 * MiB, WS_WB = 165 * MiB, WS_UB = 199 * MiB, WS_ATT = 233 * MiB, WS_MIX = 131 * MiB;
 constexpr size_t WS_END = 256 * MiB;
 constexpr int LDS_BYTES = 147456;
@@ -51,8 +51,8 @@
 constexpr int BM = 256, BK = 64, HALF = 128, HTB = HALF * BK * 2, NXCD = 8, WGM = 8;
 __host__ __device__ __forceinline__ int lds_byte(int r, int c) { const int st = (r >> 4) * 2 + (c >> 5), rr = r & 15, cc = c & 31, ob = rr * 64 + cc * 2; return st * 1024 + (ob ^ (((ob >> 9) & 1) << 5)); }
 __host__ __device__ __forceinline__ void stage_rc(int b, int& R, int& C) { const int st = b / 1024, sb = b % 1024, swz = sb ^ (((sb >> 9) & 1) << 5); R = (st >> 1) * 16 + swz / 64; C = (st & 1) * 32 + (swz % 64) / 2; }
-struct Unit { int pm, pn; };
-struct Gemm { const bf16_t* A; const bf16_t* Bt; int M, N, K; };
+struct Unit { int pm, pn, pk; };
+struct Gemm { const bf16_t* A; const bf16_t* Bt; int M, N, K; int Kp, nt; };
 struct StaticOrder {
     int nM, nN, nwg, G, c;
     __device__ void init(int M, int N, int G_, int c_) { nM = M / BM; nN = N / BM; nwg = nM * nN; G = G_; c = c_; }
@@ -60,13 +60,17 @@
         const long L = (long)i * G + c; if (L >= nwg) return false;
         int wgid = (int)L; { const int q = nwg / NXCD, r = nwg % NXCD, xcd = wgid % NXCD, off = wgid / NXCD; wgid = (xcd < r ? xcd * (q + 1) : r * (q + 1) + (xcd - r) * q) + off; }
         const int nig = WGM * nN, gid = wgid / nig, fm = gid * WGM, gsz = (nM - fm) < WGM ? (nM - fm) : WGM;
-        u.pm = fm + ((wgid % nig) % gsz); u.pn = (wgid % nig) / gsz; return true;
+        u.pm = fm + ((wgid % nig) % gsz); u.pn = (wgid % nig) / gsz; u.pk = 0; return true;
     }
 };
-template <class Epi, bool ALIGN_EPI>
-__device__ __forceinline__ void gemm_phase(LAS unsigned char* lds, const Gemm g, const StaticOrder& S, const Epi& E) {
+struct CtxSplitOrder {
+    int G, c;
+    __device__ bool next(int i, Unit& u) const { const int L = i * G + c; if (L >= 32) return false; u.pk = L & 1; u.pn = (L >> 1) & 3; u.pm = L >> 3; return true; }
+};
+template <class Epi, bool ALIGN_EPI, class Sched>
+__device__ __forceinline__ void gemm_phase(LAS unsigned char* lds, const Gemm g, const Sched& S, const Epi& E) {
     const int tid = threadIdx.x, wid = __builtin_amdgcn_readfirstlane(tid >> 6), lane = tid & 63, wr = wid >> 2, wc = wid & 3, fr = lane & 15, fq = lane >> 4;
-    const int K = g.K, nt = K / BK;
+    const int K = g.Kp, nt = g.nt;
     unsigned voffA[2];
 #pragma unroll
     for (int i = 0; i < 2; ++i) { int R, C; stage_rc(tid * 16 + i * 8192, R, C); voffA[i] = (unsigned)(R * K + C) * 2u; }
@@ -99,7 +103,7 @@
 #pragma unroll
                 for (int n = 0; n < 2; ++n) acc[a][b][m][n] = (f32x4){0.f, 0.f, 0.f, 0.f};
     bf16x8 At[4][2], B0[2][2], B1[2][2];
-    const char* cA = (const char*)g.A + (size_t)cur.pm * tstep; const char* cB = (const char*)g.Bt + (size_t)cur.pn * tstep;
+    const char* cA = (const char*)g.A + (size_t)cur.pm * tstep + (size_t)cur.pk * nt * kstep; const char* cB = (const char*)g.Bt + (size_t)cur.pn * tstep + (size_t)cur.pk * nt * kstep;
     PG8_STAGE(PG8_SB(0, 0), cB, voffA); PG8_STAGE(PG8_SB(0, 1), cB + hstep, voffA); PG8_STAGE(PG8_SA(0, 0), cA, voffA); PG8_STAGE(PG8_SA(0, 1), cA + hstep, voffA);
     if (wr == 1) PG8_BAR;
     PG8_WAIT_V(2); PG8_BAR;
@@ -107,7 +111,7 @@
     PG8_WAIT_V(6); PG8_BAR;
     for (;;) {
         const bool has_next = S.next(ui + 1, nxt);
-        const char* nA = has_next ? (const char*)g.A + (size_t)nxt.pm * tstep : cA; const char* nB = has_next ? (const char*)g.Bt + (size_t)nxt.pn * tstep : cB;
+        const char* nA = has_next ? (const char*)g.A + (size_t)nxt.pm * tstep + (size_t)nxt.pk * nt * kstep : cA; const char* nB = has_next ? (const char*)g.Bt + (size_t)nxt.pn * tstep + (size_t)nxt.pk * nt * kstep : cB;
         for (int t = 0; t < nt; t += 2) {
             const bool last = (t == nt - 2);
             const char* a1 = cA + (size_t)(t + 1) * kstep;
@@ -188,6 +192,28 @@
                         *(f32x4*)(out + ro + bj * HALF + n * 16) = r + gv[bj][n] * acc[ai][bj][m][n]; } }
     }
 };
+struct EpiResCtxSplit {
+    const float* res; float* out0; float* out1; const float* gate; float coef;
+    __device__ __forceinline__ void operator()(const f32x4 (&acc)[2][2][4][2], const Unit& u, int wr, int wc, int fr, int fq) const {
+        const int lrow0 = u.pm * BM + wr * 64 + fr, col0 = u.pn * BM + wc * 32 + 4 * fq;
+        const float* gp = gate + (size_t)4 * NMOD + col0;
+        float* out = u.pk ? out1 : out0;
+        f32x4 gv[2][2];
+#pragma unroll
+        for (int bj = 0; bj < 2; ++bj)
+#pragma unroll
+            for (int n = 0; n < 2; ++n) gv[bj][n] = *(const f32x4*)(gp + bj * HALF + n * 16) * coef;
+#pragma unroll
+        for (int ai = 0; ai < 2; ++ai)
+#pragma unroll
+            for (int m = 0; m < 4; ++m) { const size_t ro = (size_t)(lrow0 + ai * HALF + m * 16) * D + col0;
+#pragma unroll
+                for (int bj = 0; bj < 2; ++bj)
+#pragma unroll
+                    for (int n = 0; n < 2; ++n) { f32x4 v = gv[bj][n] * acc[ai][bj][m][n]; if (u.pk == 0) v = v + *(const f32x4*)(res + ro + bj * HALF + n * 16);
+                        *(f32x4*)(out + ro + bj * HALF + n * 16) = v; } }
+    }
+};
 struct EpiIn {
     bf16_t* PA; bf16_t* PB; float* BA;
     __device__ __forceinline__ void operator()(const f32x4 (&acc)[2][2][4][2], const Unit& u, int wr, int wc, int fr, int fq) const {
@@ -230,6 +256,34 @@
     const float *x, *c, *ctx, *cctx, *w_ada, *b_ada, *norm_g, *w1, *w3, *w2, *w_in, *w_out, *gconv, *galog, *gdtb, *gnormw, *lconv, *lconvb, *lwg, *lbg, *llam, *fng;
     float* out; unsigned char* ws;
 };
+
+constexpr int CV_UP = 16 * 88, CV_IN = 16 * 97, CV_OUT = 16 * 32, CV_EARLY = 3 * CV_UP, CV_ALL = 6 * CV_UP + CV_IN + CV_OUT;
+__device__ __forceinline__ void convert_weights(const Ptrs& P, unsigned char* lds, int it_lo, int it_hi, int widx, int nw, int wave, int lane, bool with_pad) {
+    float* scr = (float*)(lds + wave * 16384);
+    bf16_t* W1A = (bf16_t*)(P.ws + WS_W1A); bf16_t* W2A = (bf16_t*)(P.ws + WS_W2A); bf16_t* W1B = (bf16_t*)(P.ws + WS_W1B); bf16_t* W2B = (bf16_t*)(P.ws + WS_W2B);
+    bf16_t* WIN = (bf16_t*)(P.ws + WS_WIN); bf16_t* WOUT = (bf16_t*)(P.ws + WS_WOUT);
+    for (int it = it_lo + widx; it < it_hi; it += nw) {
+        int r = it;
+        if (r < 6 * CV_UP) {
+            const int seg = r / CV_UP; r -= seg * CV_UP; const int layer = seg / 3, kind = seg % 3;
+            if (kind < 2) { const int kb = r / 88, nbk = r % 88, sc0 = 32 * nbk; const float* W = (kind == 0 ? P.w1 : P.w3) + (size_t)layer * D * FF;
+                transpose_item(W, FF, 64 * kb, sc0, 32, layer ? W1B : W1A, D, 256 * (sc0 / 128) + (sc0 % 128) + (kind ? 128 : 0), scr, lane); }
+            else { const int kb = r / 32, nbk = r % 32; transpose_item(P.w2 + (size_t)layer * FF * D, D, 64 * kb, 32 * nbk, 32, layer ? W2B : W2A, FF, 32 * nbk, scr, lane); }
+            continue;
+        }
+        r -= 6 * CV_UP;
+        if (r < CV_IN) { const int kb = r / 97, g = r % 97;
+            if (g < 64) transpose_item(P.w_in, IN_COLS, 64 * kb, 32 * g, 32, WIN, D, 32 * g, scr, lane);
+            else if (g < 96) transpose_item(P.w_in, IN_COLS, 64 * kb, 2064 + 32 * (g - 64), 32, WIN, D, 2048 + 32 * (g - 64), scr, lane);
+            else transpose_item(P.w_in, IN_COLS, 64 * kb, 2048, 16, WIN, D, 3072, scr, lane);
+            continue; }
+        r -= CV_IN;
+        { const int kb = r / 32, nbk = r % 32; transpose_item(P.w_out, D, 64 * kb, 32 * nbk, 32, WOUT, D, 32 * nbk, scr, lane); }
+    }
+    if (with_pad) { u32x4* z = (u32x4*)(WIN + (size_t)3104 * D);
+        for (int i = widx * 64 + lane; i < 224 * D * 2 / 16; i += nw * 64) z[i] = (u32x4){0u, 0u, 0u, 0u}; }
+}
+
 
 __device__ __forceinline__ void phase_prologue(const Ptrs& P, unsigned char* lds, int tid, int lane, int wave, int bid, int G) {
     float* mods = (float*)(P.ws + WS_MODS);
@@ -263,45 +317,18 @@
         }
         __syncthreads();
     }
-    {
-        float* scr = (float*)(lds + wave * 16384);
-        const int gw = bid * 8 + wave, NGW = G * 8;
-        bf16_t* W1A = (bf16_t*)(P.ws + WS_W1A); bf16_t* W2A = (bf16_t*)(P.ws + WS_W2A); bf16_t* W1B = (bf16_t*)(P.ws + WS_W1B); bf16_t* W2B = (bf16_t*)(P.ws + WS_W2B);
-        bf16_t* WIN = (bf16_t*)(P.ws + WS_WIN); bf16_t* WOUT = (bf16_t*)(P.ws + WS_WOUT);
-        constexpr int I_UP = 16 * 88, I_DN = 44 * 32, I_IN = 16 * 97, I_OUT = 16 * 32;
-        constexpr int NITEMS = 6 * I_UP + I_IN + I_OUT;
-        static_assert(I_UP == I_DN, "item counts");
-        for (int it = gw; it < NITEMS; it += NGW) {
-            int r = it;
-            if (r < 6 * I_UP) {
-                const int seg = r / I_UP; r -= seg * I_UP; const int layer = seg / 3, kind = seg % 3;
-                if (kind < 2) { const int kb = r / 88, nbk = r % 88, sc0 = 32 * nbk; const float* W = (kind == 0 ? P.w1 : P.w3) + (size_t)layer * D * FF;
-                    transpose_item(W, FF, 64 * kb, sc0, 32, layer ? W1B : W1A, D, 256 * (sc0 / 128) + (sc0 % 128) + (kind ? 128 : 0), scr, lane); }
-                else { const int kb = r / 32, nbk = r % 32; transpose_item(P.w2 + (size_t)layer * FF * D, D, 64 * kb, 32 * nbk, 32, layer ? W2B : W2A, FF, 32 * nbk, scr, lane); }
-                continue;
-            }
-            r -= 6 * I_UP;
-            if (r < I_IN) { const int kb = r / 97, g = r % 97;
-                if (g < 64) transpose_item(P.w_in, IN_COLS, 64 * kb, 32 * g, 32, WIN, D, 32 * g, scr, lane);
-                else if (g < 96) transpose_item(P.w_in, IN_COLS, 64 * kb, 2064 + 32 * (g - 64), 32, WIN, D, 2048 + 32 * (g - 64), scr, lane);
-                else transpose_item(P.w_in, IN_COLS, 64 * kb, 2048, 16, WIN, D, 3072, scr, lane);
-                continue; }
-            r -= I_IN;
-            { const int kb = r / 32, nbk = r % 32; transpose_item(P.w_out, D, 64 * kb, 32 * nbk, 32, WOUT, D, 32 * nbk, scr, lane); }
-        }
-        u32x4* z = (u32x4*)(WIN + (size_t)3104 * D);
-        for (int i = bid * 512 + tid; i < 224 * D * 2 / 16; i += G * 512) z[i] = (u32x4){0u, 0u, 0u, 0u};
-    }
-}
-
-__device__ __forceinline__ void phase_norm_mod(const float* src_lat, const float* src_ctx, int nrows, const float* g, const float* mods, int shift_idx, int scale_idx, bf16_t* U, int gw, int NGW, int lane) {
+    convert_weights(P, lds, 0, CV_EARLY, bid * 8 + wave, G * 8, wave, lane, false);
+}
+
+__device__ __forceinline__ void phase_norm_mod(const float* src_lat, const float* src_ctx, const float* src_ctx2, int nrows, const float* g, const float* mods, int shift_idx, int scale_idx, bf16_t* U, int gw, int NGW, int lane) {
     for (int m = gw; m < nrows; m += NGW) {
         const float* xrow = (m < M_LAT) ? src_lat + (size_t)m * D : src_ctx + (size_t)(m - M_LAT) * D;
         const int mr = (m < M_LAT) ? (m >> 12) : 4;
         const float* sh = mods + (size_t)mr * NMOD + shift_idx * D; const float* sc = mods + (size_t)mr * NMOD + scale_idx * D;
         f32x4 v[4]; float ss = 0.f;
 #pragma unroll
-        for (int j = 0; j < 4; ++j) { v[j] = *(const f32x4*)(xrow + 4 * lane + 256 * j); ss += (v[j][0] * v[j][0] + v[j][1] * v[j][1]) + (v[j][2] * v[j][2] + v[j][3] * v[j][3]); }
+        for (int j = 0; j < 4; ++j) { v[j] = *(const f32x4*)(xrow + 4 * lane + 256 * j); if (src_ctx2 && m >= M_LAT) v[j] = v[j] + *(const f32x4*)(src_ctx2 + (size_t)(m - M_LAT) * D + 4 * lane + 256 * j);
+            ss += (v[j][0] * v[j][0] + v[j][1] * v[j][1]) + (v[j][2] * v[j][2] + v[j][3] * v[j][3]); }
         const float rstd = rsqrtf(wave_sum(ss) * (1.f / D) + EPS);
 #pragma unroll
         for (int j = 0; j < 4; ++j) { const int col = 4 * lane + 256 * j;
@@ -502,7 +529,9 @@
     float* QF = (float*)lds;
     unsigned char* Kb = lds + 33792;
     unsigned char* ATs = lds;
-    float* AD = (float*)(lds + 18432);
+    unsigned char* NL = lds + 18432;
+    unsigned char* TD = lds + 36864;
+    float* DG = (float*)(lds + 119040);
     float* KF = (float*)(lds + 51456); float* VF = (float*)(lds + 85248);
     unsigned char* Qb = lds + 119040;
     float* GS = (float*)(lds + 136448); float* RB = GS + 128; float* RBE = GS + 256;
@@ -583,8 +612,9 @@
             for (int jj = 0; jj < 4; ++jj) { const int r = mi * 16 + fq * 4 + jj, sc = (njp * 2 + n2) * 16 + fr;
                 const float e0 = __expf(GS[lo_ + r] - GS[lo_ + sc]), e1 = __expf(GS[lo_ + 64 + 63 - r] - GS[lo_ + 64 + 63 - sc]);
                 const float kkv = ckk[n2][jj], qkv = cqk[n2][jj];
-                AD[lo_ + r * 64 + sc] = (r > sc) ? RB[lo_ + r] * kkv * e0 : 0.f;
-                AD[lo_ + 4096 + (63 - r) * 64 + (63 - sc)] = (r < sc) ? RB[lo_ + 64 + 63 - r] * kkv * e1 : 0.f;
+                { const float a0 = (r > sc) ? RB[lo_ + r] * kkv * e0 : 0.f, a1 = (r < sc) ? RB[lo_ + 64 + 63 - r] * kkv * e1 : 0.f; const int r1 = 63 - r, c1 = 63 - sc;
+                  *(bf16_t*)(NL + lo_ + r * 144 + sc * 2) = (bf16_t)f2bf(-a0); *(bf16_t*)(NL + lo_ + 9216 + r1 * 144 + c1 * 2) = (bf16_t)f2bf(-a1);
+                  if ((r >> 4) == (sc >> 4)) { DG[lo_ + (r >> 4) * 256 + (r & 15) * 16 + (sc & 15)] = a0; DG[lo_ + 1024 + (r1 >> 4) * 256 + (r1 & 15) * 16 + (c1 & 15)] = a1; } }
                 *(bf16_t*)(ATs + lo_ + r * 144 + sc * 2) = (bf16_t)f2bf((r >= sc) ? qkv * e0 : 0.f);
                 *(bf16_t*)(ATs + lo_ + 9216 + (63 - r) * 144 + (63 - sc) * 2) = (bf16_t)f2bf((r <= sc) ? qkv * e1 : 0.f); }
         BAR_LDS();
@@ -592,12 +622,45 @@
         for (int e = 0; e < 2; ++e) { const int idx = tid + 512 * e, d = idx >> 9, row = (idx >> 3) & 63, cc = idx & 7;
             bf16_t* ATT = (bf16_t*)(P.ws + WS_ATT) + ((size_t)((d * 4 + b) * 4 + h) * NCH + cn) * 4096;
             *(u32x4*)(ATT + row * 64 + cc * 8) = *(const u32x4*)(ATs + lo_ + d * 9216 + row * 144 + cc * 16); }
+        if (tid < 128) { const int d = tid >> 6, ii = (tid >> 4) & 3, c2 = tid & 15; const float* Lb = DG + lo_ + d * 1024 + ii * 256;
+            float x[16];
+#pragma unroll
+            for (int r = 0; r < 16; ++r) { float sv = (r == c2) ? 1.f : 0.f;
+#pragma unroll
+                for (int j = 0; j < r; ++j) sv -= Lb[r * 16 + j] * x[j];
+                x[r] = sv; *(bf16_t*)(TD + lo_ + d * 5120 + (ii * 16 + r) * 80 + c2 * 2) = (bf16_t)f2bf(sv); *(bf16_t*)(TD + lo_ + d * 5120 + (ii * 16 + r) * 80 + (16 + c2) * 2) = (bf16_t)0; } }
+        BAR_LDS();
         {
-            const int d = tid >> 8, cc = tid & 255;
-            const float* src = (cc < 128) ? VF + lo_ + cc : KF + lo_ + (cc - 128); const float* scl = ((cc < 128) ? RB : RBE) + lo_ + d * 64;
-            bf16_t* dst = (bf16_t*)(P.ws + (cc < 128 ? WS_UB : WS_WB)) + ((size_t)((d * 4 + b) * 4 + h) * NCH + cn) * 64 * 128 + (cc & 127);
-            int sb_ = d ? 63 * KP : 0, ss_ = d ? -KP : KP; asm volatile("" : "+v"(sb_), "+v"(ss_));
-            gdn_solve((const LAS float*)src, (const LAS float*)scl, (const LAS float*)(AD + lo_ + d * 4096), dst, sb_, ss_);
+            const int d = wave >> 2;
+            unsigned char* XT = lds + lo_ + (wave < 4 ? 127232 + wave * 2304 : 137984 + (wave - 4) * 2304);
+            const unsigned char* NLd = NL + lo_ + d * 9216; const unsigned char* TDd = TD + lo_ + d * 5120;
+            const float* rb = RB + lo_ + d * 64; const float* rbe = RBE + lo_ + d * 64;
+            for (int t4 = 0; t4 < 4; ++t4) {
+                const int tile = (wave & 3) * 4 + t4, cc = tile * 16 + fr;
+                const float* src = (cc < 128) ? VF + lo_ + cc : KF + lo_ + (cc - 128); const float* scl = (cc < 128) ? rb : rbe;
+                bf16_t* dst = (bf16_t*)(P.ws + (cc < 128 ? WS_UB : WS_WB)) + ((size_t)((d * 4 + b) * 4 + h) * NCH + cn) * 64 * 128 + (cc & 127);
+                { u32x4 z4 = (u32x4){0u, 0u, 0u, 0u}; *(u32x4*)(XT + lane * 16) = z4; *(u32x4*)(XT + 1024 + lane * 16) = z4; if (lane < 16) *(u32x4*)(XT + 2048 + lane * 16) = z4; }
+                asm volatile("s_waitcnt lgkmcnt(0)" ::: "memory");
+#pragma unroll
+                for (int i = 0; i < 4; ++i) {
+                    f32x4 acc;
+#pragma unroll
+                    for (int jj = 0; jj < 4; ++jj) { const int ip = i * 16 + fq * 4 + jj, ri = d ? 63 - ip : ip; acc[jj] = src[ri * KP] * scl[ip]; }
+#pragma unroll
+                    for (int p = 0; p < (i + 1) / 2; ++p) { const bf16x8 a = ldfrag(NLd, i * 16 + fr, 144, p * 64 + fq * 16), bb = ldfrag(XT, fr, 144, p * 64 + fq * 16);
+                        acc = __builtin_amdgcn_mfma_f32_16x16x32_bf16(a, bb, acc, 0, 0, 0); }
+                    { u32x2 w2; w2.x = pk2(acc[0], acc[1]); w2.y = pk2(acc[2], acc[3]); *(u32x2*)(XT + fr * 144 + (i * 16 + fq * 4) * 2) = w2; }
+                    asm volatile("s_waitcnt lgkmcnt(0)" ::: "memory");
+                    bf16x8 yb = ldfrag(XT, fr, 144, i * 32 + (fq & 1) * 16);
+                    if (fq >= 2) yb = (bf16x8){0, 0, 0, 0, 0, 0, 0, 0};
+                    const bf16x8 ta = ldfrag(TDd, i * 16 + fr, 80, fq * 16);
+                    const f32x4 xv = __builtin_amdgcn_mfma_f32_16x16x32_bf16(ta, yb, (f32x4){0.f, 0.f, 0.f, 0.f}, 0, 0, 0);
+                    { u32x2 w2; w2.x = pk2(xv[0], xv[1]); w2.y = pk2(xv[2], xv[3]); *(u32x2*)(XT + fr * 144 + (i * 16 + fq * 4) * 2) = w2; }
+#pragma unroll
+                    for (int jj = 0; jj < 4; ++jj) dst[(i * 16 + fq * 4 + jj) * 128] = (bf16_t)f2bf(xv[jj]);
+                    asm volatile("s_waitcnt lgkmcnt(0)" ::: "memory");
+                }
+            }
         }
         BAR_LDS();
     }
@@ -922,7 +985,7 @@
     P.out = args.out; P.ws = args.ws;
     unsigned char* ws = args.ws;
     const float* mods = (const float*)(ws + WS_MODS);
-    bf16_t* U = (bf16_t*)(ws + WS_U); bf16_t* HID = (bf16_t*)(ws + WS_HID); float* H1CTX = (float*)(ws + WS_H1CTX);
+    bf16_t* U = (bf16_t*)(ws + WS_U); bf16_t* HID = (bf16_t*)(ws + WS_HID); float* H1CTX = (float*)(ws + WS_H1CTX); float* H1CTX2 = (float*)(ws + WS_H1CTX2);
     LAS unsigned char* ldsl = (LAS unsigned char*)lds;
     const int lo = args.ph_lo, hi = args.ph_hi;
 #ifndef REP_MASK
@@ -940,14 +1003,21 @@
 
     if (hi > N_PHASES) cg::this_grid().sync();
     if (IN(0)) for (int rep_ = 0; rep_ < 1 + ((REP_MASK >> 0) & 1); ++rep_) { if (rep_) __syncthreads(); phase_prologue(P, lds, tid, lane, wave, bid, G); } SEAM(0);
-    if (IN(1)) for (int rep_ = 0; rep_ < 1 + ((REP_MASK >> 1) & 1); ++rep_) { if (rep_) __syncthreads(); phase_norm_mod(P.x, P.ctx, M_TOT, P.norm_g, mods, 0, 1, U, gw, NGW, lane); } SEAM(1);
-    if (IN(2)) for (int rep_ = 0; rep_ < 1 + ((REP_MASK >> 2) & 1); ++rep_) { if (rep_) __syncthreads(); pg8::Gemm g{U, (const bf16_t*)(ws + WS_W1A), M_TOT, 2 * FF, D}; pg8::StaticOrder S; S.init(M_TOT, 2 * FF, G, bid); pg8::EpiSwiglu E{HID};
-        pg8::gemm_phase<pg8::EpiSwiglu, true>(ldsl, g, S, E); } SEAM(2);
-    if (IN(3)) for (int rep_ = 0; rep_ < 1 + ((REP_MASK >> 3) & 1); ++rep_) { if (rep_) __syncthreads(); pg8::Gemm g{HID, (const bf16_t*)(ws + WS_W2A), M_TOT, D, FF}; pg8::StaticOrder S; S.init(M_TOT, D, G, bid);
-        pg8::EpiRes E{P.x, P.ctx, P.out, H1CTX, mods + 2 * D, 0.5f}; pg8::gemm_phase<pg8::EpiRes, true>(ldsl, g, S, E); } SEAM(3);
-    if (IN(4)) for (int rep_ = 0; rep_ < 1 + ((REP_MASK >> 4) & 1); ++rep_) { if (rep_) __syncthreads(); phase_norm_mod(P.out, H1CTX, M_TOT, P.norm_g + D, mods, 3, 4, U, gw, NGW, lane); } SEAM(4);
-    if (IN(5)) for (int rep_ = 0; rep_ < 1 + ((REP_MASK >> 5) & 1); ++rep_) { if (rep_) __syncthreads(); pg8::Gemm g{U, (const bf16_t*)(ws + WS_WIN), M_TOT, NIN, D}; pg8::StaticOrder S; S.init(M_TOT, NIN, G, bid);
-        pg8::EpiIn E{(bf16_t*)(ws + WS_PA), (bf16_t*)(ws + WS_PB), (float*)(ws + WS_BA)}; pg8::gemm_phase<pg8::EpiIn, true>(ldsl, g, S, E); } SEAM(5);
+    if (IN(1)) for (int rep_ = 0; rep_ < 1 + ((REP_MASK >> 1) & 1); ++rep_) { if (rep_) __syncthreads(); phase_norm_mod(P.x, P.ctx, nullptr, M_TOT, P.norm_g, mods, 0, 1, U, gw, NGW, lane); } SEAM(1);
+    if (IN(2)) for (int rep_ = 0; rep_ < 1 + ((REP_MASK >> 2) & 1); ++rep_) { if (rep_) __syncthreads(); pg8::Gemm g{U, (const bf16_t*)(ws + WS_W1A), M_TOT, 2 * FF, D, D, (D) / 64}; pg8::StaticOrder S; S.init(M_TOT, 2 * FF, G, bid); pg8::EpiSwiglu E{HID};
+        pg8::gemm_phase<pg8::EpiSwiglu, true, pg8::StaticOrder>(ldsl, g, S, E); } SEAM(2);
+    if (IN(3)) for (int rep_ = 0; rep_ < 1 + ((REP_MASK >> 3) & 1); ++rep_) { if (rep_) __syncthreads();
+        { pg8::Gemm g{HID, (const bf16_t*)(ws + WS_W2A), M_LAT, D, FF, FF, FF / 64}; pg8::StaticOrder S; S.init(M_LAT, D, G, bid);
+          pg8::EpiRes E{P.x, P.ctx, P.out, H1CTX, mods + 2 * D, 0.5f}; pg8::gemm_phase<pg8::EpiRes, true, pg8::StaticOrder>(ldsl, g, S, E); }
+        __syncthreads();
+        if (bid < 32) {
+            pg8::Gemm g{HID + (size_t)M_LAT * FF, (const bf16_t*)(ws + WS_W2A), M_CTX, D, FF, FF, FF / 128}; pg8::CtxSplitOrder S{G, bid};
+            pg8::EpiResCtxSplit E{P.ctx, H1CTX, H1CTX2, mods + 2 * D, 0.5f}; pg8::gemm_phase<pg8::EpiResCtxSplit, true, pg8::CtxSplitOrder>(ldsl, g, S, E);
+        } else convert_weights(P, lds, CV_EARLY, CV_ALL, (bid - 32) * 8 + wave, (G - 32) * 8, wave, lane, true);
+    } SEAM(3);
+    if (IN(4)) for (int rep_ = 0; rep_ < 1 + ((REP_MASK >> 4) & 1); ++rep_) { if (rep_) __syncthreads(); phase_norm_mod(P.out, H1CTX, H1CTX2, M_TOT, P.norm_g + D, mods, 3, 4, U, gw, NGW, lane); } SEAM(4);
+    if (IN(5)) for (int rep_ = 0; rep_ < 1 + ((REP_MASK >> 5) & 1); ++rep_) { if (rep_) __syncthreads(); pg8::Gemm g{U, (const bf16_t*)(ws + WS_WIN), M_TOT, NIN, D, D, (D) / 64}; pg8::StaticOrder S; S.init(M_TOT, NIN, G, bid);
+        pg8::EpiIn E{(bf16_t*)(ws + WS_PA), (bf16_t*)(ws + WS_PB), (float*)(ws + WS_BA)}; pg8::gemm_phase<pg8::EpiIn, true, pg8::StaticOrder>(ldsl, g, S, E); } SEAM(5);
     if (IN(6)) for (int rep_ = 0; rep_ < 1 + ((REP_MASK >> 6) & 1); ++rep_) { if (rep_) __syncthreads();
         gdn_prep_phase(P, lds, tid, lane, wave, bid, G);
     } SEAM(6);
@@ -966,13 +1036,13 @@
     if (IN(8)) for (int rep_ = 0; rep_ < 1 + ((REP_MASK >> 8) & 1); ++rep_) { if (rep_) __syncthreads();
         gdn_combine(P, gw, NGW, lane);
     } SEAM(8);
-    if (IN(9)) for (int rep_ = 0; rep_ < 1 + ((REP_MASK >> 9) & 1); ++rep_) { if (rep_) __syncthreads(); pg8::Gemm g{(const bf16_t*)(ws + WS_MIX), (const bf16_t*)(ws + WS_WOUT), M_LAT, D, D}; pg8::StaticOrder S; S.init(M_LAT, D, G, bid);
-        pg8::EpiRes E{P.out, P.out, P.out, P.out, mods + 5 * D, 1.0f}; pg8::gemm_phase<pg8::EpiRes, true>(ldsl, g, S, E); } SEAM(9);
-    if (IN(10)) for (int rep_ = 0; rep_ < 1 + ((REP_MASK >> 10) & 1); ++rep_) { if (rep_) __syncthreads(); phase_norm_mod(P.out, P.out, M_LAT, P.norm_g + 2 * D, mods, 6, 7, U, gw, NGW, lane); } SEAM(10);
-    if (IN(11)) for (int rep_ = 0; rep_ < 1 + ((REP_MASK >> 11) & 1); ++rep_) { if (rep_) __syncthreads(); pg8::Gemm g{U, (const bf16_t*)(ws + WS_W1B), M_LAT, 2 * FF, D}; pg8::StaticOrder S; S.init(M_LAT, 2 * FF, G, bid); pg8::EpiSwiglu E{HID};
-        pg8::gemm_phase<pg8::EpiSwiglu, true>(ldsl, g, S, E); } SEAM(11);
-    if (IN(12)) for (int rep_ = 0; rep_ < 1 + ((REP_MASK >> 12) & 1); ++rep_) { if (rep_) __syncthreads(); pg8::Gemm g{HID, (const bf16_t*)(ws + WS_W2B), M_LAT, D, FF}; pg8::StaticOrder S; S.init(M_LAT, D, G, bid);
-        pg8::EpiRes E{P.out, P.out, P.out, P.out, mods + 8 * D, 0.5f}; pg8::gemm_phase<pg8::EpiRes, true>(ldsl, g, S, E); } SEAM(12);
+    if (IN(9)) for (int rep_ = 0; rep_ < 1 + ((REP_MASK >> 9) & 1); ++rep_) { if (rep_) __syncthreads(); pg8::Gemm g{(const bf16_t*)(ws + WS_MIX), (const bf16_t*)(ws + WS_WOUT), M_LAT, D, D, D, (D) / 64}; pg8::StaticOrder S; S.init(M_LAT, D, G, bid);
+        pg8::EpiRes E{P.out, P.out, P.out, P.out, mods + 5 * D, 1.0f}; pg8::gemm_phase<pg8::EpiRes, true, pg8::StaticOrder>(ldsl, g, S, E); } SEAM(9);
+    if (IN(10)) for (int rep_ = 0; rep_ < 1 + ((REP_MASK >> 10) & 1); ++rep_) { if (rep_) __syncthreads(); phase_norm_mod(P.out, P.out, nullptr, M_LAT, P.norm_g + 2 * D, mods, 6, 7, U, gw, NGW, lane); } SEAM(10);
+    if (IN(11)) for (int rep_ = 0; rep_ < 1 + ((REP_MASK >> 11) & 1); ++rep_) { if (rep_) __syncthreads(); pg8::Gemm g{U, (const bf16_t*)(ws + WS_W1B), M_LAT, 2 * FF, D, D, (D) / 64}; pg8::StaticOrder S; S.init(M_LAT, 2 * FF, G, bid); pg8::EpiSwiglu E{HID};
+        pg8::gemm_phase<pg8::EpiSwiglu, true, pg8::StaticOrder>(ldsl, g, S, E); } SEAM(11);
+    if (IN(12)) for (int rep_ = 0; rep_ < 1 + ((REP_MASK >> 12) & 1); ++rep_) { if (rep_) __syncthreads(); pg8::Gemm g{HID, (const bf16_t*)(ws + WS_W2B), M_LAT, D, FF, FF, (FF) / 64}; pg8::StaticOrder S; S.init(M_LAT, D, G, bid);
+        pg8::EpiRes E{P.out, P.out, P.out, P.out, mods + 8 * D, 0.5f}; pg8::gemm_phase<pg8::EpiRes, true, pg8::StaticOrder>(ldsl, g, S, E); } SEAM(12);
     if (IN(13)) for (int rep_ = 0; rep_ < 1 + ((REP_MASK >> 13) & 1); ++rep_) { if (rep_) __syncthreads();
         for (int m = gw; m < M_LAT; m += NGW) { float* row = P.out + (size_t)m * D; f32x4 v[4]; float ss = 0.f;
 #pragma unroll
```

New measurement: 1.201 ms. -7.0%, faster.
